# Kernel tuning notes

Measured on AMD Instinct MI355X. Metric: run time of the kernel, lower is better.

## Reference

```python
"""One inference step of a hybrid autoregressive decoder trunk (DEPTH layers) serving a prompt group and a sample group with the same weights.

Per layer:
  a = RMSNorm(x)*(1+scale1)+shift1                       (adaLN from per-sequence c)
  one combined input projection -> [HGRN2 q,f,i,g | GatedDeltaNet q,k,v,z,beta,a | branch gates a,b]
  HGRN2 branch: gated linear recurrence with state expansion, lower-bounded forget gate, output gate
  GatedDeltaNet branch: causal depthwise conv (width 4) + SiLU on q/k/v, L2-norm q/k, per-head decay, delta rule, gated RMSNorm
  merge = sigmoid(gate_a)*(o_hgrn W_a) + sigmoid(gate_b)*(o_gdn W_b); mix = merge W_o
  x = x + gate1 * RMSNorm(mix)                               (sandwich norm)
  a = RMSNorm(x)*(1+scale2)+shift2; x = x + gate2 * RMSNorm(relu(a W_up)^2 W_down)

Inputs:
  x_prompt (BATCH, SEQ, D_MODEL)            new sequences, positions 0..SEQ-1
  x_sample (DEC_BATCH, DEC_SEQ, D_MODEL)    new tokens at positions PAST_LEN..PAST_LEN+DEC_SEQ-1
  state_hgrn (DEPTH, DEC_BATCH, HG_HEADS, HG_DK, HG_DV)        HGRN2 recurrent state
  state_gdn  (DEPTH, DEC_BATCH, GDN_V_HEADS, GDN_DK, GDN_DV)   gated-delta recurrent state
  cache_conv (DEPTH, DEC_BATCH, CONV_W-1, CONV_CH)             last CONV_W-1 pre-conv q/k/v rows
  c_prompt (BATCH, D_MODEL), c_sample (DEC_BATCH, D_MODEL)     conditioning vectors
  weights with a leading DEPTH axis (lb_logits has DEPTH+1 rows)
Returns the tuple:
  y_prompt (BATCH, SEQ, D_MODEL), y_sample (DEC_BATCH, DEC_SEQ, D_MODEL),
  state_hgrn_prompt (DEPTH, BATCH, HG_HEADS, HG_DK, HG_DV),
  state_gdn_prompt (DEPTH, BATCH, GDN_V_HEADS, GDN_DK, GDN_DV),
  cache_conv_prompt (DEPTH, BATCH, CONV_W-1, CONV_CH),
  state_hgrn_sample (DEPTH, DEC_BATCH, HG_HEADS, HG_DK, HG_DV),
  state_gdn_sample (DEPTH, DEC_BATCH, GDN_V_HEADS, GDN_DK, GDN_DV),
  cache_conv_sample (DEPTH, DEC_BATCH, CONV_W-1, CONV_CH)
"""
import math
import jax
import jax.numpy as jnp
from jax import lax
import numpy as np

D_MODEL = 2048
BATCH = 4
SEQ = 2048
DEPTH = 1
DEC_BATCH = 128
DEC_SEQ = 4

HG_HEADS = 16
HG_DK = 128
HG_DV = 128
HG_CHUNK = 32
GDN_QK_HEADS = 16
GDN_V_HEADS = 32
GDN_DK = 128
GDN_DV = 128
GDN_CHUNK = 64
CONV_W = 4
D_FF = 4 * D_MODEL
NORM_EPS = 1e-6

HG_W = HG_HEADS * HG_DK
HG_VW = HG_HEADS * HG_DV
GDN_QK_W = GDN_QK_HEADS * GDN_DK
GDN_V_W = GDN_V_HEADS * GDN_DV
CONV_CH = 2 * GDN_QK_W + GDN_V_W
GDN_SCALE = GDN_DK ** -0.5
IN_SPLITS = (HG_W, HG_W, HG_VW, HG_VW, GDN_QK_W, GDN_QK_W, GDN_V_W, GDN_V_W, GDN_V_HEADS, GDN_V_HEADS, D_MODEL, D_MODEL)
N_IN = 4 * HG_W + 2 * GDN_QK_W + 2 * GDN_V_W + 2 * GDN_V_HEADS + 2 * D_MODEL


def rmsnorm(x, g):
    x32 = x.astype(jnp.float32)
    return x32 * lax.rsqrt(jnp.mean(x32 * x32, axis=-1, keepdims=True) + NORM_EPS) * g.astype(jnp.float32)


def l2norm(x):
    return x * lax.rsqrt(jnp.sum(x * x, axis=-1, keepdims=True) + NORM_EPS)


def to_chunks(x, C, n):
    B, T = x.shape[0], x.shape[1]
    x = jnp.pad(x, [(0, 0), (0, n * C - T)] + [(0, 0)] * (x.ndim - 2))
    x = x.reshape((B, n, C) + x.shape[2:])
    return jnp.moveaxis(x, (1, 3), (0, 2))


def from_chunks(x, T):
    n, B, H, C, D = x.shape
    x = jnp.moveaxis(x, (0, 2), (1, 3)).reshape(B, n * C, H, D)
    return x[:, :T]


def hgrn2_scan(q, f, inp, S0):
    """HGRN2: S_t = diag(f_t) S_{t-1} + (1-f_t) outer i_t ; o_t = S_t^T q_t (chunkwise, exact per token).
    q, f: (B,T,H,DK); inp: (B,T,H,DV); S0: (B,H,DK,DV)."""
    T = q.shape[1]
    C = min(HG_CHUNK, T)
    n = -(-T // C)
    log_f = jnp.log(f)
    k = 1.0 - f
    qc, gc, kc, ic = [to_chunks(a, C, n) for a in (q, log_f, k, inp)]
    causal = jnp.tril(jnp.ones((C, C), dtype=bool))
    ref = C // 2

    def step(S, xs):
        q_, g_, k_, i_ = xs
        G = jnp.cumsum(g_, axis=2)
        G_ref = G[:, :, ref:ref + 1]
        G_last = G[:, :, C - 1:C]
        A = jnp.einsum('bhtd,bhsd->bhts', q_ * jnp.exp(G - G_ref), k_ * jnp.exp(G_ref - G))
        A = jnp.where(causal, A, 0.0)
        o = (jnp.einsum('bhts,bhsv->bhtv', A, i_)
             + jnp.einsum('bhtd,bhdv->bhtv', q_ * jnp.exp(G), S))
        S = (jnp.exp(G_last[:, :, 0])[..., None] * S
             + jnp.einsum('bhsd,bhsv->bhdv', k_ * jnp.exp(G_last - G), i_))
        return S, o

    S, o = lax.scan(step, S0, (qc, gc, kc, ic))
    return from_chunks(o, T), S


def gdn_scan(q, k, v, log_a, beta, S0):
    """Gated delta rule: S_t = a_t (I - b_t k_t k_t^T) S_{t-1} + b_t k_t v_t^T ; o_t = S_t^T q_t
    (chunkwise WY form, exact per token). q,k: (B,T,H,DK); v: (B,T,H,DV); log_a, beta: (B,T,H)."""
    T = q.shape[1]
    C = min(GDN_CHUNK, T)
    n = -(-T // C)
    qc, kc, vc, gc, bc = [to_chunks(a, C, n) for a in (q, k, v, log_a, beta)]
    incl = jnp.tril(jnp.ones((C, C), dtype=bool))
    strict = jnp.tril(jnp.ones((C, C), dtype=bool), -1)
    eye = jnp.eye(C, dtype=jnp.float32)

    def step(S, xs):
        q_, k_, v_, g_, b_ = xs
        gam = jnp.cumsum(g_, axis=-1)
        L = jnp.exp(jnp.where(incl, gam[..., :, None] - gam[..., None, :], -jnp.inf))
        kb = k_ * b_[..., None]
        A = jnp.where(strict, jnp.einsum('bhtd,bhsd->bhts', kb, k_) * L, 0.0)
        rhs = jnp.concatenate([v_ * b_[..., None], kb * jnp.exp(gam)[..., None]], axis=-1)
        X = lax.linalg.triangular_solve(A + eye, rhs, left_side=True, lower=True, unit_diagonal=True)
        u, w = X[..., :GDN_DV], X[..., GDN_DV:]
        v_new = u - jnp.einsum('bhtd,bhdv->bhtv', w, S)
        attn = jnp.einsum('bhtd,bhsd->bhts', q_, k_) * L
        o = (jnp.einsum('bhtd,bhdv->bhtv', q_ * jnp.exp(gam)[..., None], S)
             + jnp.einsum('bhts,bhsv->bhtv', attn, v_new))
        g_last = gam[..., C - 1:C]
        S = (jnp.exp(g_last)[..., None] * S
             + jnp.einsum('bhsd,bhsv->bhdv', k_ * jnp.exp(g_last - gam)[..., None], v_new))
        return S, o

    S, o = lax.scan(step, S0, (qc, kc, vc, gc, bc))
    return from_chunks(o, T), S


def token_mixer(a, conv_buf, s_hg, s_gdn, lb, w_in, conv_w, A_log, dt_bias,
                hg_norm_g, gdn_norm_g, w_out_hg, w_out_gdn, w_o):
    B, T, _ = a.shape
    f32 = jnp.float32
    proj = jnp.matmul(a, w_in).astype(f32)
    offsets = [int(o) for o in np.cumsum(IN_SPLITS)[:-1]]
    hq, hf, hi, hg, gq, gk, gv, gz, gb, ga, gate_a, gate_b = jnp.split(proj, offsets, axis=-1)

    q_h = jax.nn.silu(hq).reshape(B, T, HG_HEADS, HG_DK)
    f_h = (lb + (1.0 - lb) * jax.nn.sigmoid(hf)).reshape(B, T, HG_HEADS, HG_DK)
    i_h = hi.reshape(B, T, HG_HEADS, HG_DV)
    o_hg, s_hg_new = hgrn2_scan(q_h, f_h, i_h, s_hg.astype(f32))
    o_hg = (rmsnorm(o_hg, hg_norm_g) * jax.nn.silu(hg.reshape(B, T, HG_HEADS, HG_DV))).reshape(B, T, HG_VW)

    u = jnp.concatenate([gq, gk, gv], axis=-1)
    ucat = jnp.concatenate([conv_buf.astype(f32), u], axis=1)
    cw = conv_w.astype(f32)
    conv = cw[0] * ucat[:, 0:T]
    for j in range(1, CONV_W):
        conv = conv + cw[j] * ucat[:, j:j + T]
    conv_buf_new = ucat[:, T:]
    conv = jax.nn.silu(conv)
    cq, ck, cv = jnp.split(conv, [GDN_QK_W, 2 * GDN_QK_W], axis=-1)
    rep = GDN_V_HEADS // GDN_QK_HEADS
    q_g = jnp.repeat(l2norm(cq.reshape(B, T, GDN_QK_HEADS, GDN_DK)), rep, axis=2) * GDN_SCALE
    k_g = jnp.repeat(l2norm(ck.reshape(B, T, GDN_QK_HEADS, GDN_DK)), rep, axis=2)
    v_g = cv.reshape(B, T, GDN_V_HEADS, GDN_DV)
    beta = jax.nn.sigmoid(gb)
    log_a = -jnp.exp(A_log.astype(f32)) * jax.nn.softplus(ga + dt_bias.astype(f32))
    o_gdn, s_gdn_new = gdn_scan(q_g, k_g, v_g, log_a, beta, s_gdn.astype(f32))
    o_gdn = (rmsnorm(o_gdn, gdn_norm_g) * jax.nn.silu(gz.reshape(B, T, GDN_V_HEADS, GDN_DV))).reshape(B, T, GDN_V_W)

    merged = (jax.nn.sigmoid(gate_a) * jnp.matmul(o_hg, w_out_hg)
              + jax.nn.sigmoid(gate_b) * jnp.matmul(o_gdn, w_out_gdn))
    return jnp.matmul(merged, w_o), conv_buf_new, s_hg_new, s_gdn_new


def run_trunk(x, c, conv_buf, st_hg, st_gdn, lb_logits, w_ada, b_ada, norm_g, w_in, conv_w,
              A_log, dt_bias, hg_norm_g, gdn_norm_g, w_out_hg, w_out_gdn, w_o, w_up, w_down):
    f32 = jnp.float32
    lbs = jnp.cumsum(jax.nn.softmax(lb_logits.astype(f32), axis=0), axis=0)
    h = x.astype(f32)
    cs = jax.nn.silu(c.astype(f32))
    new_conv, new_hg, new_gdn = [], [], []
    for l in range(DEPTH):
        mod = jnp.matmul(cs, w_ada[l]) + b_ada[l]
        sh1, sc1, g1, sh2, sc2, g2 = [m[:, None, :] for m in jnp.split(mod, 6, axis=-1)]
        a = rmsnorm(h, norm_g[l, 0]) * (1.0 + sc1) + sh1
        mix, cb, shg, sgd = token_mixer(a, conv_buf[l], st_hg[l], st_gdn[l], lbs[l], w_in[l], conv_w[l],
                                        A_log[l], dt_bias[l], hg_norm_g[l], gdn_norm_g[l],
                                        w_out_hg[l], w_out_gdn[l], w_o[l])
        h = h + g1 * rmsnorm(mix, norm_g[l, 1])
        a = rmsnorm(h, norm_g[l, 2]) * (1.0 + sc2) + sh2
        ff = jnp.matmul(jnp.square(jax.nn.relu(jnp.matmul(a, w_up[l]))), w_down[l])
        h = h + g2 * rmsnorm(ff, norm_g[l, 3])
        new_conv.append(cb)
        new_hg.append(shg)
        new_gdn.append(sgd)
    return h.astype(x.dtype), jnp.stack(new_conv), jnp.stack(new_hg), jnp.stack(new_gdn)


def setup_inputs(seed: int = 0) -> dict:
    key = jax.random.key(seed)
    ks = jax.random.split(key, 24)
    f32 = jnp.float32

    def nrm(k, shape, scale):
        return jax.random.normal(k, shape, f32) * scale

    dt = jnp.exp(jax.random.uniform(ks[14], (DEPTH, GDN_V_HEADS), f32, math.log(1e-3), math.log(1e-1)))
    return {
        "x_prompt": nrm(ks[0], (BATCH, SEQ, D_MODEL), 1.0),
        "x_sample": nrm(ks[1], (DEC_BATCH, DEC_SEQ, D_MODEL), 1.0),
        "state_hgrn": nrm(ks[2], (DEPTH, DEC_BATCH, HG_HEADS, HG_DK, HG_DV), 0.5),
        "state_gdn": nrm(ks[3], (DEPTH, DEC_BATCH, GDN_V_HEADS, GDN_DK, GDN_DV), 0.1),
        "cache_conv": nrm(ks[4], (DEPTH, DEC_BATCH, CONV_W - 1, CONV_CH), 1.0),
        "c_prompt": nrm(ks[5], (BATCH, D_MODEL), 1.0),
        "c_sample": nrm(ks[6], (DEC_BATCH, D_MODEL), 1.0),
        "lb_logits": nrm(ks[7], (DEPTH + 1, HG_W), 0.1),
        "w_ada": nrm(ks[8], (DEPTH, D_MODEL, 6 * D_MODEL), 0.5 * D_MODEL ** -0.5),
        "b_ada": nrm(ks[9], (DEPTH, 6 * D_MODEL), 0.02),
        "norm_g": 1.0 + nrm(ks[10], (DEPTH, 4, D_MODEL), 0.02),
        "w_in": nrm(ks[11], (DEPTH, D_MODEL, N_IN), D_MODEL ** -0.5),
        "conv_w": nrm(ks[12], (DEPTH, CONV_W, CONV_CH), CONV_W ** -0.5),
        "A_log": jnp.log(jax.random.uniform(ks[13], (DEPTH, GDN_V_HEADS), f32, 1.0, 16.0)),
        "dt_bias": dt + jnp.log(-jnp.expm1(-dt)),
        "hg_norm_g": 1.0 + nrm(ks[15], (DEPTH, HG_DV), 0.02),
        "gdn_norm_g": 1.0 + nrm(ks[16], (DEPTH, GDN_DV), 0.02),
        "w_out_hg": nrm(ks[17], (DEPTH, HG_VW, D_MODEL), HG_VW ** -0.5),
        "w_out_gdn": nrm(ks[18], (DEPTH, GDN_V_W, D_MODEL), GDN_V_W ** -0.5),
        "w_o": nrm(ks[19], (DEPTH, D_MODEL, D_MODEL), D_MODEL ** -0.5),
        "w_up": nrm(ks[20], (DEPTH, D_MODEL, D_FF), D_MODEL ** -0.5),
        "w_down": nrm(ks[21], (DEPTH, D_FF, D_MODEL), D_FF ** -0.5),
    }


def reference(x_prompt, x_sample, state_hgrn, state_gdn, cache_conv, c_prompt, c_sample,
              lb_logits, w_ada, b_ada, norm_g, w_in, conv_w, A_log, dt_bias, hg_norm_g, gdn_norm_g,
              w_out_hg, w_out_gdn, w_o, w_up, w_down):
    sdt = state_hgrn.dtype
    zero_conv = jnp.zeros((DEPTH, BATCH, CONV_W - 1, CONV_CH), cache_conv.dtype)
    zero_hg = jnp.zeros((DEPTH, BATCH, HG_HEADS, HG_DK, HG_DV), sdt)
    zero_gdn = jnp.zeros((DEPTH, BATCH, GDN_V_HEADS, GDN_DK, GDN_DV), state_gdn.dtype)
    y_prompt, conv_p, hg_p, gdn_p = run_trunk(
        x_prompt, c_prompt, zero_conv, zero_hg, zero_gdn, lb_logits, w_ada, b_ada, norm_g, w_in, conv_w,
        A_log, dt_bias, hg_norm_g, gdn_norm_g, w_out_hg, w_out_gdn, w_o, w_up, w_down)
    y_sample, conv_s, hg_s, gdn_s = run_trunk(
        x_sample, c_sample, cache_conv, state_hgrn, state_gdn, lb_logits, w_ada, b_ada, norm_g, w_in, conv_w,
        A_log, dt_bias, hg_norm_g, gdn_norm_g, w_out_hg, w_out_gdn, w_o, w_up, w_down)
    return (y_prompt, y_sample,
            hg_p.astype(sdt), gdn_p.astype(state_gdn.dtype), conv_p.astype(cache_conv.dtype),
            hg_s.astype(sdt), gdn_s.astype(state_gdn.dtype), conv_s.astype(cache_conv.dtype))
```

## Files before the change

kernel.hip:

```cpp
#include <hip/hip_runtime.h>
#include <hip/hip_cooperative_groups.h>
#include <cstdio>
#include <cstdint>
namespace cg = cooperative_groups;
__device__ __forceinline__ int lane_id_() { int l; asm volatile("v_mbcnt_lo_u32_b32 %0, -1, 0\n\tv_mbcnt_hi_u32_b32 %0, -1, %0" : "=v"(l)); return l; }
namespace pg8 {
#define PG8_LAS __attribute__((address_space(3)))
typedef unsigned short bf16_t;
typedef short bf16x8 __attribute__((ext_vector_type(8)));
typedef float f32x4 __attribute__((ext_vector_type(4)));
typedef unsigned u32x4 __attribute__((ext_vector_type(4)));
constexpr int BM = 256, BK = 64, HALF = 128, HTB = HALF * BK * 2  , STAGE_BYTES = 8 * HTB, NXCD = 8, WGM = 8;

__host__ __device__ __forceinline__ int lds_byte(int r, int c) { const int st = (r >> 4) * 2 + (c >> 5), rr = r & 15, cc = c & 31, ob = rr * 64 + cc * 2; return st * 1024 + (ob ^ (((ob >> 9) & 1) << 5)); }
__host__ __device__ __forceinline__ void stage_rc(int b, int& R, int& C) { const int st = b / 1024, sb = b % 1024, swz = sb ^ (((sb >> 9) & 1) << 5); R = (st >> 1) * 16 + swz / 64; C = (st & 1) * 32 + (swz % 64) / 2; }
__host__ __device__ __forceinline__ int perm32(int rho) { const int n = rho >> 4, i = rho & 15; return 8 * (i >> 2) + 4 * n + (i & 3); }

struct Unit { int pm, pn; };
struct Gemm { const bf16_t* A; const bf16_t* Bt; int lda, ldb, K; };

struct StaticOrder {
    int nM, nN, nwg, G, c;
    __host__ __device__ void init(int M, int N, int G_, int c_) { nM = M / BM; nN = N / BM; nwg = nM * nN; G = G_; c = c_; }
    __host__ __device__ bool next(int i, Unit& u) const {
        const long L = (long)i * G + c; if (L >= nwg) return false;
        int wgid = (int)L; { const int q = nwg / NXCD, r = nwg % NXCD, xcd = wgid % NXCD, off = wgid / NXCD; wgid = (xcd < r ? xcd * (q + 1) : r * (q + 1) + (xcd - r) * q) + off; }
        const int nig = WGM * nN, gid = wgid / nig, fm = gid * WGM, gsz = (nM - fm) < WGM ? (nM - fm) : WGM;
        u.pm = fm + ((wgid % nig) % gsz); u.pn = (wgid % nig) / gsz; return true;
    }
    __device__ __forceinline__ void a_ready(const Unit&) const {}
    __device__ __forceinline__ void done(const Unit&) const {}
};

__device__ __forceinline__ unsigned cvt_pk_bf16(float lo, float hi) { unsigned r; asm volatile("v_cvt_pk_bf16_f32 %0, %1, %2" : "=v"(r) : "v"(lo), "v"(hi)); return r; }

template <class Epi, class Sched, bool ALIGN_EPI = false, bool SP2 = false>
__device__ __forceinline__ void gemm_phase(PG8_LAS unsigned char* lds, const Gemm g, const Sched& S, const Epi& E, int wid_in) {
    const int wid = wid_in, lane = lane_id_(), tid = wid * 64 + lane, wr = wid >> 2, wc = wid & 3, fr = lane & 15, fq = lane >> 4;
    const int K = g.K, nt = K / BK;
    unsigned voffA[2], voffB[2];
#pragma unroll
    for (int i = 0; i < 2; ++i) { int R, C; stage_rc(tid * 16 + i * 8192, R, C); const int Rb = Epi::PERM ? ((R & ~31) + perm32(R & 31)) : R;
        voffA[i] = (unsigned)(R * g.lda + C) * 2u; voffB[i] = (unsigned)(Rb * g.ldb + C) * 2u; }
    const size_t kstep = (size_t)(BK * 2);
    const size_t hstepA = (size_t)HALF * g.lda * 2, hstepB = (size_t)HALF * g.ldb * 2;
    const size_t tstepA = 2 * hstepA, tstepB = 2 * hstepB;
    const unsigned ldsw = (unsigned)wid * 1024u;
    const int aoff = lds_byte(wr * 64 + fr, fq * 8), boff = lds_byte(wc * 32 + fr, fq * 8);
#define PG8_SA(b, h) (((b) * 2 + (h)) * HTB)
#define PG8_SB(b, h) ((4 + (b) * 2 + (h)) * HTB)
#define PG8_STAGE(bufoff, gbase, voff) do { _Pragma("unroll") for (int _i = 0; _i < 2; ++_i) \
        __builtin_amdgcn_global_load_lds((const unsigned*)((const char*)(gbase) + (voff)[_i]), (PG8_LAS unsigned*)(lds + (bufoff) + ldsw + _i * 8192), 16, 0, 0); } while (0)
#define PG8_LDA(dst, b, h) do { _Pragma("unroll") for (int m = 0; m < 4; ++m) _Pragma("unroll") for (int k = 0; k < 2; ++k) dst[m][k] = *(const PG8_LAS bf16x8*)(lds + PG8_SA(b, h) + aoff + m * 2048 + k * 1024); } while (0)
#define PG8_LDB(dst, b, h) do { _Pragma("unroll") for (int n = 0; n < 2; ++n) _Pragma("unroll") for (int k = 0; k < 2; ++k) dst[n][k] = *(const PG8_LAS bf16x8*)(lds + PG8_SB(b, h) + boff + n * 2048 + k * 1024); } while (0)
#define PG8_MMA(ai, bj, At, Bt) do { __builtin_amdgcn_s_setprio(1); _Pragma("unroll") for (int m = 0; m < 4; ++m) _Pragma("unroll") for (int n = 0; n < 2; ++n) _Pragma("unroll") for (int k = 0; k < 2; ++k) \
        acc[ai][bj][m][n] = __builtin_amdgcn_mfma_f32_16x16x32_bf16(Bt[n][k], At[m][k], acc[ai][bj][m][n], 0, 0, 0); __builtin_amdgcn_s_setprio(0); } while (0)
#define PG8_WAIT_V(n) asm volatile("s_waitcnt vmcnt(" #n ")" ::: "memory")
#define PG8_WAIT_L(n) asm volatile("s_waitcnt lgkmcnt(" #n ")" ::: "memory")
#define PG8_BAR __builtin_amdgcn_s_barrier()
#define PG8_SCHED __builtin_amdgcn_sched_barrier(0)
    Unit cur, nxt; int ui = 0;
    if (!S.next(0, cur)) return;
    f32x4 acc[2][2][4][2];
#pragma unroll
    for (int a = 0; a < 2; ++a)
#pragma unroll
        for (int b = 0; b < 2; ++b)
#pragma unroll
            for (int m = 0; m < 4; ++m)
#pragma unroll
                for (int n = 0; n < 2; ++n) acc[a][b][m][n] = (f32x4){0.f, 0.f, 0.f, 0.f};
    bf16x8 At[4][2], B0[2][2], B1[2][2];
    const char* cA = (const char*)g.A + (size_t)cur.pm * tstepA; const char* cB = (const char*)g.Bt + (size_t)cur.pn * tstepB;
    S.a_ready(cur);
    if constexpr (SP2) {
        PG8_STAGE(PG8_SB(0, 0), cB, voffB); PG8_STAGE(PG8_SB(0, 1), cB + hstepB, voffB); PG8_STAGE(PG8_SA(0, 0), cA, voffA); PG8_STAGE(PG8_SA(0, 1), cA + hstepA, voffA);
        if (wr == 1) PG8_BAR;
        PG8_WAIT_V(2); PG8_BAR;
        PG8_STAGE(PG8_SB(1, 0), cB + kstep, voffB); PG8_STAGE(PG8_SA(1, 0), cA + kstep, voffA); PG8_STAGE(PG8_SB(1, 1), cB + hstepB + kstep, voffB);
        PG8_WAIT_V(6); PG8_BAR;
    } else {
        PG8_STAGE(PG8_SB(0, 0), cB, voffB); PG8_STAGE(PG8_SA(0, 0), cA, voffA); PG8_STAGE(PG8_SB(0, 1), cB + hstepB, voffB); PG8_STAGE(PG8_SA(0, 1), cA + hstepA, voffA);
        if (wr == 1) PG8_BAR;
        PG8_WAIT_V(4); PG8_BAR;
        PG8_STAGE(PG8_SB(1, 0), cB + kstep, voffB); PG8_STAGE(PG8_SA(1, 0), cA + kstep, voffA); PG8_STAGE(PG8_SB(1, 1), cB + hstepB + kstep, voffB);
        PG8_WAIT_V(6); PG8_BAR;
    }
    for (;;) {
        const bool has_next = S.next(ui + 1, nxt);
        const char* nA = has_next ? (const char*)g.A + (size_t)nxt.pm * tstepA : cA; const char* nB = has_next ? (const char*)g.Bt + (size_t)nxt.pn * tstepB : cB;
        for (int t = 0; t < nt; t += 2) {
            const bool last = (t == nt - 2);
            const char* a1 = cA + (size_t)(t + 1) * kstep;
            const char* a2 = last ? nA : cA + (size_t)(t + 2) * kstep; const char* b2 = last ? nB : cB + (size_t)(t + 2) * kstep;
            const char* a3 = a2 + kstep; const char* b3 = b2 + kstep;
            if (last && has_next) S.a_ready(nxt);
            if constexpr (SP2) {
            PG8_LDB(B0, 0, 0); PG8_LDB(B1, 0, 1); PG8_SCHED; PG8_LDA(At, 0, 0); PG8_STAGE(PG8_SA(1, 1), a1 + hstepA, voffA);
            PG8_WAIT_V(8); PG8_WAIT_L(0); PG8_BAR; PG8_MMA(0, 0, At, B0); PG8_MMA(0, 1, At, B1); PG8_BAR; PG8_SCHED;
            PG8_LDA(At, 0, 1); PG8_STAGE(PG8_SB(0, 0), b2, voffB); PG8_STAGE(PG8_SB(0, 1), b2 + hstepB, voffB); PG8_STAGE(PG8_SA(0, 0), a2, voffA);
            PG8_WAIT_V(8); PG8_WAIT_L(0); PG8_BAR; PG8_MMA(1, 0, At, B0); PG8_MMA(1, 1, At, B1); PG8_BAR; PG8_SCHED;
            PG8_LDB(B0, 1, 0); PG8_LDB(B1, 1, 1); PG8_SCHED; PG8_LDA(At, 1, 0); PG8_STAGE(PG8_SA(0, 1), a2 + hstepA, voffA);
            PG8_WAIT_V(8); PG8_WAIT_L(0); PG8_BAR; PG8_MMA(0, 0, At, B0); PG8_MMA(0, 1, At, B1); PG8_BAR; PG8_SCHED;
            PG8_LDA(At, 1, 1); PG8_STAGE(PG8_SB(1, 0), b3, voffB); PG8_STAGE(PG8_SB(1, 1), b3 + hstepB, voffB); PG8_STAGE(PG8_SA(1, 0), a3, voffA);
            PG8_WAIT_V(8); PG8_WAIT_L(0); PG8_BAR; PG8_MMA(1, 0, At, B0); PG8_MMA(1, 1, At, B1); PG8_BAR; PG8_SCHED;
            } else {
            PG8_LDB(B0, 0, 0); PG8_SCHED; PG8_LDA(At, 0, 0); PG8_STAGE(PG8_SA(1, 1), a1 + hstepA, voffA);
            PG8_WAIT_L(8); PG8_BAR; PG8_WAIT_L(0); PG8_MMA(0, 0, At, B0); PG8_BAR; PG8_SCHED;
            PG8_LDB(B1, 0, 1); PG8_STAGE(PG8_SB(0, 0), b2, voffB);
            PG8_BAR; PG8_WAIT_L(0); PG8_MMA(0, 1, At, B1); PG8_BAR;
            PG8_LDA(At, 0, 1); PG8_STAGE(PG8_SA(0, 0), a2, voffA);
            PG8_BAR; PG8_WAIT_L(0); PG8_MMA(1, 0, At, B0); PG8_BAR; PG8_SCHED;
            PG8_STAGE(PG8_SB(0, 1), b2 + hstepB, voffB);
            PG8_WAIT_V(6); PG8_BAR; PG8_MMA(1, 1, At, B1); PG8_BAR;
            PG8_LDB(B0, 1, 0); PG8_SCHED; PG8_LDA(At, 1, 0); PG8_STAGE(PG8_SA(0, 1), a2 + hstepA, voffA);
            PG8_WAIT_L(8); PG8_BAR; PG8_WAIT_L(0); PG8_MMA(0, 0, At, B0); PG8_BAR; PG8_SCHED;
            PG8_LDB(B1, 1, 1); PG8_STAGE(PG8_SB(1, 0), b3, voffB);
            PG8_BAR; PG8_WAIT_L(0); PG8_MMA(0, 1, At, B1); PG8_BAR;
            PG8_LDA(At, 1, 1); PG8_STAGE(PG8_SA(1, 0), a3, voffA);
            PG8_BAR; PG8_WAIT_L(0); PG8_MMA(1, 0, At, B0); PG8_BAR; PG8_SCHED;
            PG8_STAGE(PG8_SB(1, 1), b3 + hstepB, voffB);
            PG8_WAIT_V(6); PG8_BAR; PG8_MMA(1, 1, At, B1); PG8_BAR;
            }
        }
        if constexpr (ALIGN_EPI) { if (wr == 0) PG8_BAR; }
        if constexpr (!Epi::AFTER_DRAIN) { E(acc, cur, wr, wc, fr, fq); S.done(cur); }
        if (!has_next) break;
#pragma unroll
        for (int a = 0; a < 2; ++a)
#pragma unroll
            for (int b = 0; b < 2; ++b)
#pragma unroll
                for (int m = 0; m < 4; ++m)
#pragma unroll
                    for (int n = 0; n < 2; ++n) acc[a][b][m][n] = (f32x4){0.f, 0.f, 0.f, 0.f};
        cur = nxt; cA = nA; cB = nB; ++ui;
        if constexpr (ALIGN_EPI) { if (wr == 1) PG8_BAR; }
    }
    PG8_WAIT_V(0);
    if constexpr (!ALIGN_EPI) { if (wr == 0) PG8_BAR; }
    PG8_BAR;
    if constexpr (Epi::AFTER_DRAIN) { E.fused(acc, cur, wr, wc, fr, fq, lds, wid, lane); S.done(cur); }
#undef PG8_SA
#undef PG8_SB
#undef PG8_STAGE
#undef PG8_LDA
#undef PG8_LDB
#undef PG8_MMA
#undef PG8_WAIT_V
#undef PG8_WAIT_L
#undef PG8_BAR
#undef PG8_SCHED
}
}


#define LAS __attribute__((address_space(3)))
typedef unsigned short bf16;
typedef float f32x4 __attribute__((ext_vector_type(4)));
typedef float f32x2 __attribute__((ext_vector_type(2)));
typedef short bf16x8 __attribute__((ext_vector_type(8)));
typedef unsigned u32x4 __attribute__((ext_vector_type(4)));
typedef unsigned u32x2 __attribute__((ext_vector_type(2)));

#ifndef REP_MASK
#define REP_MASK 0
#endif
#define NREP(k) (1 + ((REP_MASK >> (k)) & 1))
constexpr int NWAVES = 8, NTHREADS = 512;
constexpr int DM = 2048, MROWS = 8704, NPROMPT = 8192, NSEQ = 132, SEQ = 2048, DSEQ = 4;
constexpr int N_IN = 24640, N_INP = 24832, CONVCH = 8192, DFF = 8192, NADA = 12288;
constexpr float EPS = 1e-6f;
constexpr int LDS_BYTES = 147456;

enum { I_XP = 0, I_XS, I_SHG, I_SGD, I_CC, I_CP, I_CS, I_LB, I_WADA, I_BADA, I_NG, I_WIN, I_CW, I_ALOG, I_DTB, I_HGN, I_GDN, I_WOHG, I_WOGD, I_WO, I_WUP, I_WDN };
constexpr size_t O_Y = 0, O_HGP = 17825792, O_GDP = 18874368, O_CCP = 20971520, O_HGS = 21069824, O_GDS = 54624256, O_CCS = 121733120, O_END = 124878848;
constexpr size_t MiB = 1u << 20;
constexpr size_t WS_MOD = 1 * MiB, WS_BTOUT = 8 * MiB, WS_BTO = 32 * MiB, WS_BTUP = 40 * MiB, WS_BTDN = 72 * MiB, WS_BTIN = 104 * MiB, WS_A1 = 201 * MiB;
constexpr size_t WS_QHP = 235 * MiB, WS_FP = 267 * MiB, WS_IP = 331 * MiB, WS_UP = 363 * MiB, WS_GH = 491 * MiB, WS_GZ = 525 * MiB, WS_SA = 593 * MiB, WS_SB = 627 * MiB, WS_BL = 661 * MiB;
constexpr size_t WS_QHS = 664 * MiB, WS_FS = 666 * MiB, WS_IS = 670 * MiB, WS_US = 672 * MiB;
constexpr size_t WS_GREC = 680 * MiB, WS_HREC = 104 * MiB, WS_UCS = 218 * MiB, WS_O16 = 235 * MiB;
constexpr size_t WS_OA = 363 * MiB, WS_T1 = 680 * MiB, WS_MG = 748 * MiB, WS_MIX = 782 * MiB, WS_H = 850 * MiB, WS_U2 = 235 * MiB, WS_FF = 782 * MiB;
constexpr size_t WS_END = 970 * MiB;

__device__ __forceinline__ unsigned f2bf(float f) { unsigned u = __float_as_uint(f); return (u + 0x7fffu + ((u >> 16) & 1u)) >> 16; }
typedef float f32x2c_t __attribute__((ext_vector_type(2))); typedef __bf16 bf16x2c_t __attribute__((ext_vector_type(2)));
__device__ __forceinline__ unsigned pk2(float lo, float hi) { f32x2c_t v = {lo, hi}; bf16x2c_t b = __builtin_convertvector(v, bf16x2c_t); return __builtin_bit_cast(unsigned, b); }
__device__ __forceinline__ float bf2f(unsigned h) { return __uint_as_float(h << 16); }
__device__ __forceinline__ float bflo(unsigned w) { return __uint_as_float(w << 16); }
__device__ __forceinline__ float bfhi(unsigned w) { return __uint_as_float(w & 0xffff0000u); }
__device__ __forceinline__ float sigmoidf_(float x) { return __builtin_amdgcn_rcpf(1.0f + __expf(-x)); }
__device__ __forceinline__ float siluf_(float x) { return x * sigmoidf_(x); }
__device__ __forceinline__ float wave_sum(float v) {
#pragma unroll
    for (int o = 1; o < 64; o <<= 1) v += __shfl_xor(v, o);
    return v;
}
__device__ __forceinline__ float wave_sum_sw(float v) {
    v += __builtin_bit_cast(float, __builtin_amdgcn_ds_swizzle(__builtin_bit_cast(int, v), (1 << 10) | 0x1f));
    v += __builtin_bit_cast(float, __builtin_amdgcn_ds_swizzle(__builtin_bit_cast(int, v), (2 << 10) | 0x1f));
    v += __builtin_bit_cast(float, __builtin_amdgcn_ds_swizzle(__builtin_bit_cast(int, v), (4 << 10) | 0x1f));
    v += __builtin_bit_cast(float, __builtin_amdgcn_ds_swizzle(__builtin_bit_cast(int, v), (8 << 10) | 0x1f));
    v += __builtin_bit_cast(float, __builtin_amdgcn_ds_swizzle(__builtin_bit_cast(int, v), (16 << 10) | 0x1f));
    return __builtin_bit_cast(float, __builtin_amdgcn_readlane(__builtin_bit_cast(int, v), 0)) + __builtin_bit_cast(float, __builtin_amdgcn_readlane(__builtin_bit_cast(int, v), 32));
}
#define LDS_WAIT() asm volatile("s_waitcnt lgkmcnt(0)" ::: "memory")

struct Args { const float* in[22]; float* out; unsigned char* ws; int ph_lo, ph_hi; };
typedef __attribute__((address_space(4))) const unsigned char* kargp_t;
struct PA {
    kargp_t kp;
    static __device__ __forceinline__ PA get() { PA p; p.kp = (kargp_t)__builtin_amdgcn_kernarg_segment_ptr(); asm volatile("" : "+s"(p.kp)); return p; }
    __device__ __forceinline__ const float* in(int i) const { typedef const float* cfp; return ((__attribute__((address_space(4))) const cfp*)kp)[i]; }
    __device__ __forceinline__ float* out() const { typedef float* fp; return *((__attribute__((address_space(4))) const fp*)(kp + 176)); }
    __device__ __forceinline__ unsigned char* ws() const { typedef unsigned char* up; return *((__attribute__((address_space(4))) const up*)(kp + 184)); }
    __device__ __forceinline__ int ph_lo() const { return *((__attribute__((address_space(4))) const int*)(kp + 192)); }
    __device__ __forceinline__ int ph_hi() const { return *((__attribute__((address_space(4))) const int*)(kp + 196)); }
};
static_assert(sizeof(Args) == 200, "Args layout");
__device__ __forceinline__ bool ph_in(int k) { const PA p = PA::get(); return p.ph_lo() <= k && k < p.ph_hi(); }

template <int MODE> __device__ __forceinline__ float actf(float v) {
    if (MODE == 1) return siluf_(v);
    if (MODE == 2) return sigmoidf_(v);
    if (MODE == 3) { const float r = fmaxf(v, 0.f); return r * r; }
    return v;
}
template <int MODE> __device__ __forceinline__ void tile_store_bf16(const f32x4 (&acc)[2][2][4][2], bf16* base, int ld, int row0, int col0) {
#pragma unroll
    for (int ai = 0; ai < 2; ++ai)
#pragma unroll
        for (int m = 0; m < 4; ++m) {
            bf16* rowp = base + (size_t)(row0 + ai * 128 + m * 16) * ld + col0;
#pragma unroll
            for (int bj = 0; bj < 2; ++bj) {
                const f32x4 v0 = acc[ai][bj][m][0], v1 = acc[ai][bj][m][1];
                u32x4 w;
                w.x = pk2(actf<MODE>(v0[0]), actf<MODE>(v0[1])); w.y = pk2(actf<MODE>(v0[2]), actf<MODE>(v0[3]));
                w.z = pk2(actf<MODE>(v1[0]), actf<MODE>(v1[1])); w.w = pk2(actf<MODE>(v1[2]), actf<MODE>(v1[3]));
                *(u32x4*)(rowp + bj * 128) = w;
            }
        }
}
__device__ __forceinline__ void tile_store_f32(const f32x4 (&acc)[2][2][4][2], float* base, int ld, int row0, int col0) {
#pragma unroll
    for (int ai = 0; ai < 2; ++ai)
#pragma unroll
        for (int m = 0; m < 4; ++m) {
            float* rowp = base + (size_t)(row0 + ai * 128 + m * 16) * ld + col0;
#pragma unroll
            for (int bj = 0; bj < 2; ++bj) { *(f32x4*)(rowp + bj * 128) = acc[ai][bj][m][0]; *(f32x4*)(rowp + bj * 128 + 4) = acc[ai][bj][m][1]; }
        }
}

struct EpiIn {
    static constexpr bool PERM = true, AFTER_DRAIN = false;
    unsigned char* ws; const float *lbl, *alog, *dtb;
    __device__ __forceinline__ void operator()(const f32x4 (&acc)[2][2][4][2], const pg8::Unit& u, int wr, int wc, int fr, int fq) const {
        const int pn = u.pn, row0 = u.pm * 256 + wr * 64 + fr, cl = wc * 32 + 8 * fq;
        const bool smp = u.pm >= 32; const int rowq = smp ? row0 - NPROMPT : row0;
        if (pn >= 8 && pn < 16) {
            const int c0 = (pn - 8) * 256 + cl;
            float lb[2][8];
#pragma unroll
            for (int bj = 0; bj < 2; ++bj)
#pragma unroll
                for (int j = 0; j < 8; ++j) { const int c = c0 + bj * 128 + j; lb[bj][j] = sigmoidf_(lbl[c] - lbl[2048 + c]); }
#pragma unroll
            for (int ai = 0; ai < 2; ++ai)
#pragma unroll
                for (int m = 0; m < 4; ++m) {
                    float* rowp = (float*)(ws + (smp ? WS_FS : WS_FP)) + (size_t)(rowq + ai * 128 + m * 16) * 2048 + c0;
#pragma unroll
                    for (int bj = 0; bj < 2; ++bj) {
                        const f32x4 v0 = acc[ai][bj][m][0], v1 = acc[ai][bj][m][1]; f32x4 o0, o1;
#pragma unroll
                        for (int j = 0; j < 4; ++j) { o0[j] = lb[bj][j] + (1.f - lb[bj][j]) * sigmoidf_(v0[j]); o1[j] = lb[bj][4 + j] + (1.f - lb[bj][4 + j]) * sigmoidf_(v1[j]); }
                        *(f32x4*)(rowp + bj * 128) = o0; *(f32x4*)(rowp + bj * 128 + 4) = o1;
                    }
                }
            return;
        }
        if (pn == 96) {
            if (wc < 2) {
#pragma unroll
                for (int ai = 0; ai < 2; ++ai)
#pragma unroll
                    for (int m = 0; m < 4; ++m) {
                        float* rowp = (float*)(ws + WS_BL) + (size_t)(row0 + ai * 128 + m * 16) * 64 + cl;
                        const f32x4 v0 = acc[ai][0][m][0], v1 = acc[ai][0][m][1]; f32x4 o0, o1;
#pragma unroll
                        for (int j = 0; j < 4; ++j) {
                            if (wc == 0) { o0[j] = sigmoidf_(v0[j]); o1[j] = sigmoidf_(v1[j]); }
                            else { const int h0 = 8 * fq + j, h1 = 8 * fq + 4 + j; const float x0 = v0[j] + dtb[h0], x1 = v1[j] + dtb[h1];
                                   o0[j] = -expf(alog[h0]) * (fmaxf(x0, 0.f) + log1pf(expf(-fabsf(x0)))); o1[j] = -expf(alog[h1]) * (fmaxf(x1, 0.f) + log1pf(expf(-fabsf(x1)))); }
                        }
                        *(f32x4*)(rowp) = o0; *(f32x4*)(rowp + 4) = o1;
                    }
            }
            return;
        }
        size_t boff; int ld, c0, mode, rowb = row0;
        if (pn < 8)       { boff = smp ? WS_QHS : WS_QHP; ld = 2048; c0 = pn * 256; mode = 1; rowb = rowq; }
        else if (pn < 24) { boff = smp ? WS_IS : WS_IP;   ld = 2048; c0 = (pn - 16) * 256; mode = 0; rowb = rowq; }
        else if (pn < 32) { boff = WS_GH; ld = 2048; c0 = (pn - 24) * 256; mode = 1; }
        else if (pn < 64) { boff = smp ? WS_US : WS_UP;   ld = 8192; c0 = (pn - 32) * 256; mode = 0; rowb = rowq; }
        else if (pn < 80) { boff = WS_GZ; ld = 4096; c0 = (pn - 64) * 256; mode = 1; }
        else if (pn < 88) { boff = WS_SA; ld = 2048; c0 = (pn - 80) * 256; mode = 2; }
        else              { boff = WS_SB; ld = 2048; c0 = (pn - 88) * 256; mode = 2; }
        bf16* base = (bf16*)(ws + boff);
        if (mode == 0) tile_store_bf16<0>(acc, base, ld, rowb, c0 + cl);
        else if (mode == 1) tile_store_bf16<1>(acc, base, ld, rowb, c0 + cl);
        else tile_store_bf16<2>(acc, base, ld, rowb, c0 + cl);
    }
};
struct EpiOut1 {
    static constexpr bool PERM = true, AFTER_DRAIN = false;
    float* T1; const bf16* SA;
    __device__ __forceinline__ void operator()(const f32x4 (&acc)[2][2][4][2], const pg8::Unit& u, int wr, int wc, int fr, int fq) const {
        const int row0 = u.pm * 256 + wr * 64 + fr, c0 = u.pn * 256 + wc * 32 + 8 * fq;
#pragma unroll
        for (int ai = 0; ai < 2; ++ai)
#pragma unroll
            for (int m = 0; m < 4; ++m) {
                const size_t ro = (size_t)(row0 + ai * 128 + m * 16) * 2048 + c0;
#pragma unroll
                for (int bj = 0; bj < 2; ++bj) {
                    const u32x4 s = *(const u32x4*)(SA + ro + bj * 128);
                    const f32x4 v0 = acc[ai][bj][m][0], v1 = acc[ai][bj][m][1];
                    f32x4 o0 = {v0[0] * bflo(s.x), v0[1] * bfhi(s.x), v0[2] * bflo(s.y), v0[3] * bfhi(s.y)};
                    f32x4 o1 = {v1[0] * bflo(s.z), v1[1] * bfhi(s.z), v1[2] * bflo(s.w), v1[3] * bfhi(s.w)};
                    *(f32x4*)(T1 + ro + bj * 128) = o0; *(f32x4*)(T1 + ro + bj * 128 + 4) = o1;
                }
            }
    }
};
struct EpiOut2 {
    static constexpr bool PERM = true, AFTER_DRAIN = false;
    const float* T1; const bf16* SB; bf16* MG;
    __device__ __forceinline__ void operator()(const f32x4 (&acc)[2][2][4][2], const pg8::Unit& u, int wr, int wc, int fr, int fq) const {
        const int row0 = u.pm * 256 + wr * 64 + fr, c0 = u.pn * 256 + wc * 32 + 8 * fq;
#pragma unroll
        for (int ai = 0; ai < 2; ++ai)
#pragma unroll
            for (int m = 0; m < 4; ++m) {
                const size_t ro = (size_t)(row0 + ai * 128 + m * 16) * 2048 + c0;
#pragma unroll
                for (int bj = 0; bj < 2; ++bj) {
                    const u32x4 s = *(const u32x4*)(SB + ro + bj * 128);
                    const f32x4 t0 = *(const f32x4*)(T1 + ro + bj * 128), t1 = *(const f32x4*)(T1 + ro + bj * 128 + 4);
                    const f32x4 v0 = acc[ai][bj][m][0], v1 = acc[ai][bj][m][1];
                    u32x4 w;
                    w.x = pk2(t0[0] + v0[0] * bflo(s.x), t0[1] + v0[1] * bfhi(s.x)); w.y = pk2(t0[2] + v0[2] * bflo(s.y), t0[3] + v0[3] * bfhi(s.y));
                    w.z = pk2(t1[0] + v1[0] * bflo(s.z), t1[1] + v1[1] * bfhi(s.z)); w.w = pk2(t1[2] + v1[2] * bflo(s.w), t1[3] + v1[3] * bfhi(s.w));
                    *(u32x4*)(MG + ro + bj * 128) = w;
                }
            }
    }
};
struct EpiF32 {
    static constexpr bool PERM = true, AFTER_DRAIN = false;
    float* O; int ld;
    __device__ __forceinline__ void operator()(const f32x4 (&acc)[2][2][4][2], const pg8::Unit& u, int wr, int wc, int fr, int fq) const {
        tile_store_f32(acc, O, ld, u.pm * 256 + wr * 64 + fr, u.pn * 256 + wc * 32 + 8 * fq);
    }
};
struct EpiRelu2 {
    static constexpr bool PERM = true, AFTER_DRAIN = false;
    bf16* O; int ld;
    __device__ __forceinline__ void operator()(const f32x4 (&acc)[2][2][4][2], const pg8::Unit& u, int wr, int wc, int fr, int fq) const {
        tile_store_bf16<3>(acc, O, ld, u.pm * 256 + wr * 64 + fr, u.pn * 256 + wc * 32 + 8 * fq);
    }
};

__device__ __forceinline__ void transpose_item(const float* W, int N, bf16* WT, int ldk, int k0, int n0, int nrow0, LAS float* scr, int lane) {
#pragma unroll 8
    for (int i = 0; i < 32; ++i) { const int kk = 2 * i + (lane >> 5); scr[kk * 33 + (lane & 31)] = W[(size_t)(k0 + kk) * N + n0 + (lane & 31)]; }
    LDS_WAIT(); asm volatile("" ::: "memory");
    const int c = lane & 7;
#pragma unroll
    for (int j = 0; j < 4; ++j) { const int n = (lane >> 3) + 8 * j; const LAS float* s = scr + (8 * c) * 33 + n;
        u32x4 o; o.x = pk2(s[0 * 33], s[1 * 33]); o.y = pk2(s[2 * 33], s[3 * 33]); o.z = pk2(s[4 * 33], s[5 * 33]); o.w = pk2(s[6 * 33], s[7 * 33]);
        *(u32x4*)(WT + (size_t)(nrow0 + n) * ldk + k0 + 8 * c) = o; }
    LDS_WAIT(); asm volatile("" ::: "memory");
}
__device__ __forceinline__ void mod_item(const PA& a, LAS unsigned char* lds, int cb, int tid, int wid, int lane) {
    constexpr int AST = 264;
    LAS bf16* As = (LAS bf16*)lds;
    const float* cp = a.in(I_CP); const float* cs = a.in(I_CS); const float* W = a.in(I_WADA); const float* bada = a.in(I_BADA);
    float* mod = (float*)(a.ws() + WS_MOD);
    const int nt = wid & 3, mh = wid >> 2, fr = lane & 15, fq = lane >> 4, n = cb * 64 + nt * 16 + fr;
    f32x4 acc[5];
#pragma unroll
    for (int i = 0; i < 5; ++i) acc[i] = (f32x4){0.f, 0.f, 0.f, 0.f};
    for (int kc = 0; kc < 8; ++kc) {
        __syncthreads();
        for (int e = tid; e < 144 * 64; e += NTHREADS) {
            const int s = e >> 6, q = e & 63; u32x2 w = {0u, 0u};
            if (s < NSEQ) { const float* src = (s < 4 ? cp + (size_t)s * 2048 : cs + (size_t)(s - 4) * 2048) + kc * 256 + q * 4; const f32x4 x = *(const f32x4*)src;
                w.x = pk2(siluf_(x[0]), siluf_(x[1])); w.y = pk2(siluf_(x[2]), siluf_(x[3])); }
            *(LAS u32x2*)(As + s * AST + q * 4) = w;
        }
        __syncthreads();
#pragma unroll 2
        for (int ks = 0; ks < 8; ++ks) {
            const int k0 = kc * 256 + ks * 32 + 8 * fq;
            bf16x8 b;
#pragma unroll
            for (int j = 0; j < 8; ++j) b[j] = (short)f2bf(W[(size_t)(k0 + j) * NADA + n]);
#pragma unroll
            for (int i = 0; i < 5; ++i) {
                const int mt = mh * 5 + i;
                if (mt < 9) { const bf16x8 av = *(const LAS bf16x8*)(As + (mt * 16 + fr) * AST + ks * 32 + 8 * fq);
                    acc[i] = __builtin_amdgcn_mfma_f32_16x16x32_bf16(av, b, acc[i], 0, 0, 0); }
            }
        }
    }
    const float bb = bada[n];
#pragma unroll
    for (int i = 0; i < 5; ++i)
#pragma unroll
        for (int r = 0; r < 4; ++r) { const int s = (mh * 5 + i) * 16 + 4 * fq + r; if (s < NSEQ) mod[(size_t)s * NADA + n] = acc[i][r] + bb; }
}

__device__ __forceinline__ const float* xrow_ptr(const PA& a, int row) { return row < NPROMPT ? a.in(I_XP) + (size_t)row * DM : a.in(I_XS) + (size_t)(row - NPROMPT) * DM; }
__device__ __forceinline__ int seq_of_row(int row) { return row < NPROMPT ? (row >> 11) : 4 + ((row - NPROMPT) >> 2); }

__device__ __forceinline__ float ldg_agent(const float* p) { return __hip_atomic_load(p, __ATOMIC_RELAXED, __HIP_MEMORY_SCOPE_AGENT); }
__device__ __forceinline__ float xhalf_sum(float v) { return v + __shfl_xor(v, 32); }
__device__ __forceinline__ void hgrn_item(const PA& a, LAS float* wl, int b, int h, int quarter, int lane, float (&S)[64]) {
    const bf16* Qh = (const bf16*)(a.ws() + WS_QHS); const float* F = (const float*)(a.ws() + WS_FS); const bf16* Ih = (const bf16*)(a.ws() + WS_IS);
    bf16* O16 = (bf16*)(a.ws() + WS_O16);
    const int c = lane & 31, hh = lane >> 5, dv = quarter * 32 + c;
    const unsigned sidx = (unsigned)((b * 16 + h) * 128 + 64 * hh) * 128u + dv;
    LAS float* qs = wl; LAS float* fs = wl + 128;
#pragma unroll 1
    for (int t = 0; t < DSEQ; ++t) {
        const unsigned ro = (unsigned)(b * DSEQ + t) * 2048u + h * 128;
        const float q0 = bf2f(Qh[ro + lane]), q1 = bf2f(Qh[ro + 64 + lane]), f0 = F[ro + lane], f1 = F[ro + 64 + lane], iv = bf2f(Ih[ro + dv]);
        qs[lane] = q0; qs[64 + lane] = q1; fs[lane] = f0; fs[64 + lane] = f1;
        float o0 = 0.f, o1 = 0.f, o2 = 0.f, o3 = 0.f;
#pragma unroll
        for (int j4 = 0; j4 < 16; ++j4) {
            const f32x4 q4 = *(const LAS f32x4*)(qs + 64 * hh + 4 * j4), f4 = *(const LAS f32x4*)(fs + 64 * hh + 4 * j4);
            S[4 * j4 + 0] = fmaf(f4[0], S[4 * j4 + 0] - iv, iv); o0 = fmaf(q4[0], S[4 * j4 + 0], o0);
            S[4 * j4 + 1] = fmaf(f4[1], S[4 * j4 + 1] - iv, iv); o1 = fmaf(q4[1], S[4 * j4 + 1], o1);
            S[4 * j4 + 2] = fmaf(f4[2], S[4 * j4 + 2] - iv, iv); o2 = fmaf(q4[2], S[4 * j4 + 2], o2);
            S[4 * j4 + 3] = fmaf(f4[3], S[4 * j4 + 3] - iv, iv); o3 = fmaf(q4[3], S[4 * j4 + 3], o3);
        }
        const float o = xhalf_sum((o0 + o1) + (o2 + o3));
        if (hh == 0) O16[(unsigned)(NPROMPT + b * DSEQ + t) * 6144u + h * 128 + dv] = (bf16)(pk2(o, 0.f) & 0xffffu);
    }
    float* so = a.out() + O_HGS + sidx;
#pragma unroll
    for (int j = 0; j < 64; ++j) so[j * 128] = S[j];
}
__device__ __forceinline__ void gdn_item(const PA& a, LAS float* wl, int b, int vh, int quarter, int lane, float (&S)[64]) {
    const bf16* UC = (const bf16*)(a.ws() + WS_UCS); const float* BL = (const float*)(a.ws() + WS_BL);
    bf16* O16 = (bf16*)(a.ws() + WS_O16);
    const int c = lane & 31, hh = lane >> 5, dv = quarter * 32 + c, qh = vh >> 1;
    const unsigned sidx = (unsigned)((b * 32 + vh) * 128 + 64 * hh) * 128u + dv;
    LAS float* qs = wl; LAS float* ks = wl + 128;
#pragma unroll 1
    for (int t = 0; t < DSEQ; ++t) {
        const unsigned ro = (unsigned)(b * DSEQ + t) * 8192u + qh * 128, rv = (unsigned)(b * DSEQ + t) * 8192u + 4096 + vh * 128, rb = (unsigned)(NPROMPT + b * DSEQ + t) * 64u + vh;
        const float q0 = bf2f(UC[ro + lane]), q1 = bf2f(UC[ro + 64 + lane]), k0 = bf2f(UC[ro + 2048 + lane]), k1 = bf2f(UC[ro + 2048 + 64 + lane]), vv = bf2f(UC[rv + dv]);
        const float beta = ldg_agent(BL + rb), al = __expf(ldg_agent(BL + rb + 32));
        qs[lane] = q0; qs[64 + lane] = q1; ks[lane] = k0; ks[64 + lane] = k1;
        const float qk = wave_sum_sw(q0 * k0 + q1 * k1);
        float c0 = 0.f, c1 = 0.f, c2 = 0.f, c3 = 0.f, o0 = 0.f, o1 = 0.f, o2 = 0.f, o3 = 0.f;
#pragma unroll
        for (int j4 = 0; j4 < 16; ++j4) {
            const f32x4 k4 = *(const LAS f32x4*)(ks + 64 * hh + 4 * j4), q4 = *(const LAS f32x4*)(qs + 64 * hh + 4 * j4);
            c0 = fmaf(k4[0], S[4 * j4 + 0], c0); c1 = fmaf(k4[1], S[4 * j4 + 1], c1); c2 = fmaf(k4[2], S[4 * j4 + 2], c2); c3 = fmaf(k4[3], S[4 * j4 + 3], c3);
            o0 = fmaf(q4[0], S[4 * j4 + 0], o0); o1 = fmaf(q4[1], S[4 * j4 + 1], o1); o2 = fmaf(q4[2], S[4 * j4 + 2], o2); o3 = fmaf(q4[3], S[4 * j4 + 3], o3);
        }
        const float kS = xhalf_sum((c0 + c1) + (c2 + c3)), qS = xhalf_sum((o0 + o1) + (o2 + o3));
        const float dlt = beta * (vv - al * kS);
#pragma unroll
        for (int j4 = 0; j4 < 16; ++j4) {
            const f32x4 k4 = *(const LAS f32x4*)(ks + 64 * hh + 4 * j4);
            S[4 * j4 + 0] = fmaf(k4[0], dlt, al * S[4 * j4 + 0]); S[4 * j4 + 1] = fmaf(k4[1], dlt, al * S[4 * j4 + 1]);
            S[4 * j4 + 2] = fmaf(k4[2], dlt, al * S[4 * j4 + 2]); S[4 * j4 + 3] = fmaf(k4[3], dlt, al * S[4 * j4 + 3]);
        }
        if (hh == 0) O16[(unsigned)(NPROMPT + b * DSEQ + t) * 6144u + 2048 + vh * 128 + dv] = (bf16)(pk2(fmaf(al, qS, qk * dlt), 0.f) & 0xffffu);
    }
    float* so = a.out() + O_GDS + sidx;
#pragma unroll
    for (int j = 0; j < 64; ++j) so[j * 128] = S[j];
}

typedef float f32x16 __attribute__((ext_vector_type(16)));
typedef float f32x2_t __attribute__((ext_vector_type(2))); typedef __bf16 bf16x2_t __attribute__((ext_vector_type(2)));
#define MFMA32(a, b, c) __builtin_amdgcn_mfma_f32_32x32x16_bf16((a), (b), (c), 0, 0, 0)
__device__ __forceinline__ unsigned cvtpk(float lo, float hi) { f32x2_t v = {lo, hi}; bf16x2_t b = __builtin_convertvector(v, bf16x2_t); return __builtin_bit_cast(unsigned, b); }
__device__ __forceinline__ int crow_(int i, int h) { return (i & 3) + 8 * (i >> 2) + 4 * h; }
template <int S> __device__ __forceinline__ bf16x8 pack_acc(const f32x16& x) {
    u32x4 p; p.x = cvtpk(x[8 * S + 0], x[8 * S + 1]); p.y = cvtpk(x[8 * S + 2], x[8 * S + 3]); p.z = cvtpk(x[8 * S + 4], x[8 * S + 5]); p.w = cvtpk(x[8 * S + 6], x[8 * S + 7]);
    return __builtin_bit_cast(bf16x8, p);
}
__device__ __forceinline__ u32x4 afrag_rows(const LAS bf16* img, int stride, int row, int kt, int h) {
    const LAS u32x2* p = (const LAS u32x2*)(img + row * stride + 16 * kt + 4 * h);
    const u32x2 lo = p[0], hi = p[2];
    return (u32x4){lo.x, lo.y, hi.x, hi.y};
}
__device__ __forceinline__ u32x4 afrag_rows_scaled(const LAS bf16* img, int stride, int row, int kt, int h, float sc) {
    const u32x4 w = afrag_rows(img, stride, row, kt, h);
    return (u32x4){cvtpk(bflo(w.x) * sc, bfhi(w.x) * sc), cvtpk(bflo(w.y) * sc, bfhi(w.y) * sc), cvtpk(bflo(w.z) * sc, bfhi(w.z) * sc), cvtpk(bflo(w.w) * sc, bfhi(w.w) * sc)};
}
__device__ __forceinline__ int kidx_(int kt, int h, int j) { return 16 * kt + 8 * (j >> 2) + 4 * h + (j & 3); }

constexpr int GREC_BYTES = 73984;
constexpr int GR_W = 0, GR_Q = 16384, GR_K = 32768, GR_A = 49152, GR_U = 57344, GR_DEC = 73728, GR_IMG = 57344;
constexpr int HREC_BYTES = 57856;
constexpr int HR_Q = 0, HR_K = 16384, HR_A = 32768, HR_I = 40960, HR_DEC = 57344, HR_IMG = 57856;

constexpr int GP_QS = 0, GP_KS = 17408, GP_VS = 34816, GP_BG = 69632, GP_KK = 73728, GP_QK = 90368, GP_AS = 107008, GP_XL = 0, GP_ATT = 73728;
constexpr int GP_ST = 136, GP_XST = 264, GP_AST = 68, GP_KST = 65, GP_TST = 72;
__device__ __forceinline__ void gdn_prep_unit(const PA& a, LAS unsigned char* lds, int u, int tid, int wid, int lane) {
    asm volatile("" : "+v"(tid), "+v"(lane));
    unsigned char* ws = a.ws();
    const int b = u >> 9, qh = (u >> 5) & 15, c = u & 31;
    const bf16* UP = (const bf16*)(ws + WS_UP); const float* BL = (const float*)(ws + WS_BL); const float* cw = a.in(I_CW);
    LAS bf16* QS = (LAS bf16*)(lds + GP_QS); LAS bf16* KS = (LAS bf16*)(lds + GP_KS); LAS bf16* VS = (LAS bf16*)(lds + GP_VS);
    LAS float* BG = (LAS float*)(lds + GP_BG);
    LAS float* KKs = (LAS float*)(lds + GP_KK); LAS float* QKs = (LAS float*)(lds + GP_QK); LAS float* AS = (LAS float*)(lds + GP_AS);
    LAS bf16* XL = (LAS bf16*)(lds + GP_XL); LAS bf16* ATT = (LAS bf16*)(lds + GP_ATT);
    const int row0 = b * SEQ + c * 64;
    unsigned char* rec0 = ws + WS_GREC + (size_t)((b * 32 + 2 * qh) * 32 + c) * GREC_BYTES;
    for (int r0_ = 0; r0_ < NREP(20); ++r0_) {
        const int t = tid >> 3, cg = tid & 7;
#pragma unroll
        for (int m = 0; m < 2; ++m) {
            const int ch0 = m * 2048 + qh * 128 + cg * 16;
            float x[16];
#pragma unroll
            for (int e = 0; e < 16; ++e) x[e] = 0.f;
#pragma unroll
            for (int j = 0; j < 4; ++j) {
                const int tt = c * 64 + t - 3 + j;
                if (tt >= 0) {
                    const u32x4* src = (const u32x4*)(UP + (size_t)(row0 + t - 3 + j) * CONVCH + ch0);
                    const u32x4 w0 = src[0], w1 = src[1];
                    const f32x4* wp = (const f32x4*)(cw + (size_t)j * CONVCH + ch0);
                    const f32x4 c0 = wp[0], c1 = wp[1], c2 = wp[2], c3 = wp[3];
                    x[0] = fmaf(c0[0], bflo(w0.x), x[0]); x[1] = fmaf(c0[1], bfhi(w0.x), x[1]); x[2] = fmaf(c0[2], bflo(w0.y), x[2]); x[3] = fmaf(c0[3], bfhi(w0.y), x[3]);
                    x[4] = fmaf(c1[0], bflo(w0.z), x[4]); x[5] = fmaf(c1[1], bfhi(w0.z), x[5]); x[6] = fmaf(c1[2], bflo(w0.w), x[6]); x[7] = fmaf(c1[3], bfhi(w0.w), x[7]);
                    x[8] = fmaf(c2[0], bflo(w1.x), x[8]); x[9] = fmaf(c2[1], bfhi(w1.x), x[9]); x[10] = fmaf(c2[2], bflo(w1.y), x[10]); x[11] = fmaf(c2[3], bfhi(w1.y), x[11]);
                    x[12] = fmaf(c3[0], bflo(w1.z), x[12]); x[13] = fmaf(c3[1], bfhi(w1.z), x[13]); x[14] = fmaf(c3[2], bflo(w1.w), x[14]); x[15] = fmaf(c3[3], bfhi(w1.w), x[15]);
                }
            }
            float ss = 0.f;
#pragma unroll
            for (int e = 0; e < 16; ++e) { x[e] = siluf_(x[e]); ss = fmaf(x[e], x[e], ss); }
            ss += __shfl_xor(ss, 1); ss += __shfl_xor(ss, 2); ss += __shfl_xor(ss, 4);
            float r = rsqrtf(ss + EPS); if (m == 0) r *= 0.08838834764831845f;
            u32x4 o0, o1;
            o0.x = cvtpk(x[0] * r, x[1] * r); o0.y = cvtpk(x[2] * r, x[3] * r); o0.z = cvtpk(x[4] * r, x[5] * r); o0.w = cvtpk(x[6] * r, x[7] * r);
            o1.x = cvtpk(x[8] * r, x[9] * r); o1.y = cvtpk(x[10] * r, x[11] * r); o1.z = cvtpk(x[12] * r, x[13] * r); o1.w = cvtpk(x[14] * r, x[15] * r);
            LAS u32x4* dst = (LAS u32x4*)((m ? KS : QS) + t * GP_ST + cg * 16);
            dst[0] = o0; dst[1] = o1;
            asm volatile("" ::: "memory");
        }
#pragma unroll
        for (int m = 0; m < 2; ++m) {
            const int cl = cg * 32 + m * 16;
            const int ch0 = 4096 + (2 * qh) * 128 + cl;
            float x[16];
#pragma unroll
            for (int e = 0; e < 16; ++e) x[e] = 0.f;
#pragma unroll
            for (int j = 0; j < 4; ++j) {
                const int tt = c * 64 + t - 3 + j;
                if (tt >= 0) {
                    const u32x4* src = (const u32x4*)(UP + (size_t)(row0 + t - 3 + j) * CONVCH + ch0);
                    const u32x4 w0 = src[0], w1 = src[1];
                    const f32x4* wp = (const f32x4*)(cw + (size_t)j * CONVCH + ch0);
                    const f32x4 c0 = wp[0], c1 = wp[1], c2 = wp[2], c3 = wp[3];
                    x[0] = fmaf(c0[0], bflo(w0.x), x[0]); x[1] = fmaf(c0[1], bfhi(w0.x), x[1]); x[2] = fmaf(c0[2], bflo(w0.y), x[2]); x[3] = fmaf(c0[3], bfhi(w0.y), x[3]);
                    x[4] = fmaf(c1[0], bflo(w0.z), x[4]); x[5] = fmaf(c1[1], bfhi(w0.z), x[5]); x[6] = fmaf(c1[2], bflo(w0.w), x[6]); x[7] = fmaf(c1[3], bfhi(w0.w), x[7]);
                    x[8] = fmaf(c2[0], bflo(w1.x), x[8]); x[9] = fmaf(c2[1], bfhi(w1.x), x[9]); x[10] = fmaf(c2[2], bflo(w1.y), x[10]); x[11] = fmaf(c2[3], bfhi(w1.y), x[11]);
                    x[12] = fmaf(c3[0], bflo(w1.z), x[12]); x[13] = fmaf(c3[1], bfhi(w1.z), x[13]); x[14] = fmaf(c3[2], bflo(w1.w), x[14]); x[15] = fmaf(c3[3], bfhi(w1.w), x[15]);
                }
            }
#pragma unroll
            for (int e = 0; e < 16; ++e) x[e] = siluf_(x[e]);
            u32x4 o0, o1;
            o0.x = cvtpk(x[0], x[1]); o0.y = cvtpk(x[2], x[3]); o0.z = cvtpk(x[4], x[5]); o0.w = cvtpk(x[6], x[7]);
            o1.x = cvtpk(x[8], x[9]); o1.y = cvtpk(x[10], x[11]); o1.z = cvtpk(x[12], x[13]); o1.w = cvtpk(x[14], x[15]);
            LAS u32x4* dst = (LAS u32x4*)(VS + (cl >> 7) * (64 * GP_ST) + t * GP_ST + (cl & 127));
            dst[0] = o0; dst[1] = o1;
            asm volatile("" ::: "memory");
        }
        if (tid < 256) { const int vhh = tid >> 7, k = (tid >> 6) & 1, tt = tid & 63;
            BG[k * 128 + vhh * 64 + tt] = BL[(size_t)(row0 + tt) * 64 + k * 32 + 2 * qh + vhh]; }
    }
    __syncthreads(); asm volatile("" : "+v"(tid), "+v"(lane));
    if (wid < 2) {
        float g = BG[128 + wid * 64 + lane];
#pragma unroll
        for (int o = 1; o < 64; o <<= 1) { const float v = __shfl_up(g, o); if (lane >= o) g += v; }
        const float g63 = __shfl(g, 63);
        BG[256 + wid * 64 + lane] = g; BG[384 + wid * 64 + lane] = __expf(g); BG[512 + wid * 64 + lane] = __expf(g63 - g);
        if (lane == 63) *(float*)(rec0 + (size_t)wid * 32 * GREC_BYTES + GR_DEC) = __expf(g63);
    }
    {
        const int m = wid >> 2, rt = (wid >> 1) & 1, ct = wid & 1, r = lane & 31, h = lane >> 5;
        const LAS bf16* Am = (m ? QS : KS) + (32 * rt + r) * GP_ST + 8 * h; const LAS bf16* Bm = KS + (32 * ct + r) * GP_ST + 8 * h;
        f32x16 acc;
#pragma unroll
        for (int i = 0; i < 16; ++i) acc[i] = 0.f;
#pragma unroll
        for (int kt = 0; kt < 8; ++kt) acc = MFMA32(*(const LAS bf16x8*)(Am + 16 * kt), *(const LAS bf16x8*)(Bm + 16 * kt), acc);
        LAS float* dst = (m ? QKs : KKs) + 32 * ct + r;
#pragma unroll
        for (int i = 0; i < 16; ++i) dst[(32 * rt + crow_(i, h)) * GP_KST] = acc[i];
    }
    __syncthreads(); asm volatile("" : "+v"(tid), "+v"(lane));
    float att[16];
    for (int r2_ = 0; r2_ < NREP(23); ++r2_) {
        const int vhh = tid >> 8, e = tid & 255;
        const LAS float* bet = BG + vhh * 64; const LAS float* gam = BG + 256 + vhh * 64;
#pragma unroll
        for (int n = 0; n < 16; ++n) {
            const int idx = e + 256 * n, t = idx >> 6, s = idx & 63;
            const float L = (t >= s) ? __expf(gam[t] - gam[s]) : 0.f;
            AS[(vhh * 64 + t) * GP_AST + s] = (t > s) ? bet[t] * KKs[t * GP_KST + s] * L : 0.f;
            att[n] = -QKs[t * GP_KST + s] * L;
        }
#pragma unroll
        for (int n = 0; n < 4; ++n) {
            const int task = tid + 512 * n, vh2 = task >> 10, f = (task >> 6) & 15, l = task & 63, rt = f >> 3, kt = f & 7, r = l & 31, h = l >> 5;
            const u32x4 w = afrag_rows_scaled(QS, GP_ST, 32 * rt + r, kt, h, BG[384 + vh2 * 64 + 32 * rt + r]);
            *(u32x4*)(rec0 + (size_t)vh2 * 32 * GREC_BYTES + GR_Q + (f * 64 + l) * 16) = w;
        }
#pragma unroll
        for (int n = 0; n < 4; ++n) {
            const int task = tid + 512 * n, vh2 = task >> 10, f = (task >> 6) & 15, l = task & 63, dt = f >> 2, ts = f & 3, r = l & 31, h = l >> 5;
            float v[8];
#pragma unroll
            for (int j = 0; j < 8; ++j) { const int tok = kidx_(ts, h, j); v[j] = -bf2f(KS[tok * GP_ST + 32 * dt + r]) * BG[512 + vh2 * 64 + tok]; }
            *(u32x4*)(rec0 + (size_t)vh2 * 32 * GREC_BYTES + GR_K + (f * 64 + l) * 16) = (u32x4){cvtpk(v[0], v[1]), cvtpk(v[2], v[3]), cvtpk(v[4], v[5]), cvtpk(v[6], v[7])};
        }
    }
    __syncthreads(); asm volatile("" : "+v"(tid), "+v"(lane));
    {
        const int vhh = tid >> 8, e = tid & 255;
#pragma unroll
        for (int n = 0; n < 16; ++n) { const int idx = e + 256 * n, t = idx >> 6, s = idx & 63; ATT[(vhh * 64 + t) * GP_TST + s] = (bf16)(cvtpk(att[n], 0.f) & 0xffffu); }
    }
    float X[64];
    for (int r3_ = 0; r3_ < NREP(21); ++r3_) {
#pragma unroll
        for (int i = 0; i < 64; ++i) X[i] = 0.f;
        const int vhh = tid >> 8, cc = tid & 255;
        const LAS float* bet = BG + vhh * 64; const LAS float* eg = BG + 384 + vhh * 64;
        const LAS bf16* src = (cc < 128) ? (VS + vhh * (64 * GP_ST) + cc) : (KS + (cc - 128));
        const bool isw = cc >= 128;
#define GDN_SOLVE_QUARTER(QQ) \
        _Pragma("unroll 1") for (int tb = 4 * (QQ); tb < 4 * (QQ) + 4; ++tb) { \
            float rr[4]; \
            _Pragma("unroll") for (int i = 0; i < 4; ++i) { const int t = 4 * tb + i; const float bt = bet[t] * (isw ? eg[t] : 1.f); rr[i] = bf2f(src[t * GP_ST]) * bt; } \
            const LAS float* ar = AS + (vhh * 64 + 4 * tb) * GP_AST; \
            _Pragma("unroll") for (int s4 = 0; s4 < 4 * (QQ) + 4; ++s4) { \
                const f32x4 a0 = *(const LAS f32x4*)(ar + 4 * s4), a1 = *(const LAS f32x4*)(ar + GP_AST + 4 * s4), a2 = *(const LAS f32x4*)(ar + 2 * GP_AST + 4 * s4), a3 = *(const LAS f32x4*)(ar + 3 * GP_AST + 4 * s4); \
                _Pragma("unroll") for (int e = 0; e < 4; ++e) { const float x = X[4 * s4 + e]; rr[0] = fmaf(-a0[e], x, rr[0]); rr[1] = fmaf(-a1[e], x, rr[1]); rr[2] = fmaf(-a2[e], x, rr[2]); rr[3] = fmaf(-a3[e], x, rr[3]); } \
                if ((s4 & 1) == 1) asm volatile("" : "+v"(ar) : "v"(rr[0])); \
            } \
            const f32x4 d1 = *(const LAS f32x4*)(ar + GP_AST + 4 * tb), d2 = *(const LAS f32x4*)(ar + 2 * GP_AST + 4 * tb), d3 = *(const LAS f32x4*)(ar + 3 * GP_AST + 4 * tb); \
            rr[1] = fmaf(-d1[0], rr[0], rr[1]); \
            rr[2] = fmaf(-d2[0], rr[0], rr[2]); rr[2] = fmaf(-d2[1], rr[1], rr[2]); \
            rr[3] = fmaf(-d3[0], rr[0], rr[3]); rr[3] = fmaf(-d3[1], rr[1], rr[3]); rr[3] = fmaf(-d3[2], rr[2], rr[3]); \
            _Pragma("unroll") for (int j = 4 * (QQ); j < 4 * (QQ) + 4; ++j) if (j == tb) { X[4 * j] = rr[0]; X[4 * j + 1] = rr[1]; X[4 * j + 2] = rr[2]; X[4 * j + 3] = rr[3]; } \
        }
        GDN_SOLVE_QUARTER(0) GDN_SOLVE_QUARTER(1) GDN_SOLVE_QUARTER(2) GDN_SOLVE_QUARTER(3)
#undef GDN_SOLVE_QUARTER
    }
    __syncthreads(); asm volatile("" : "+v"(tid), "+v"(lane));
    {
        const int vhh = tid >> 8, cc = tid & 255; const float sg = (cc < 128) ? -1.f : 1.f;
#pragma unroll
        for (int t = 0; t < 64; ++t) XL[(vhh * 64 + t) * GP_XST + cc] = (bf16)(cvtpk(X[t] * sg, 0.f) & 0xffffu);
    }
    __syncthreads(); asm volatile("" : "+v"(tid), "+v"(lane));
    for (int r4_ = 0; r4_ < NREP(22); ++r4_) {
#pragma unroll
        for (int n = 0; n < 4; ++n) {
            const int task = tid + 512 * n, vh2 = task >> 10, f = (task >> 6) & 15, l = task & 63, rt = f >> 3, kt = f & 7, r = l & 31, h = l >> 5;
            const u32x4 w = afrag_rows(XL + vh2 * (64 * GP_XST) + 128, GP_XST, 32 * rt + r, kt, h);
            *(u32x4*)(rec0 + (size_t)vh2 * 32 * GREC_BYTES + GR_W + (f * 64 + l) * 16) = w;
        }
#pragma unroll
        for (int n = 0; n < 2; ++n) {
            const int task = tid + 512 * n, vh2 = task >> 9, f = (task >> 6) & 7, l = task & 63, slab = f >> 1, rt = f & 1, r = l & 31, h = l >> 5;
            const LAS bf16* src = XL + (vh2 * 64 + 32 * rt) * GP_XST + 32 * slab + r;
            unsigned w[8];
#pragma unroll
            for (int i2 = 0; i2 < 8; ++i2) w[i2] = (unsigned)src[crow_(2 * i2, h) * GP_XST] | ((unsigned)src[crow_(2 * i2 + 1, h) * GP_XST] << 16);
            u32x4* dst = (u32x4*)(rec0 + (size_t)vh2 * 32 * GREC_BYTES + GR_U + (f * 64 + l) * 32);
            dst[0] = (u32x4){w[0], w[1], w[2], w[3]}; dst[1] = (u32x4){w[4], w[5], w[6], w[7]};
        }
#pragma unroll
        for (int n = 0; n < 2; ++n) {
            const int task = tid + 512 * n, vh2 = task >> 9, f = (task >> 6) & 7, l = task & 63, rt = f >> 2, ts = f & 3, r = l & 31, h = l >> 5;
            const u32x4 w = afrag_rows(ATT + vh2 * (64 * GP_TST), GP_TST, 32 * rt + r, ts, h);
            *(u32x4*)(rec0 + (size_t)vh2 * 32 * GREC_BYTES + GR_A + (f * 64 + l) * 16) = w;
        }
    }
    __syncthreads(); asm volatile("" : "+v"(tid), "+v"(lane));
}

constexpr int HP_QT = 0, HP_KT = 17408, HP_QH = 34816, HP_KH = 52224, HP_IS = 69632, HP_GS = 87040, HP_AT = 90112;
__device__ __forceinline__ void hgrn_prep_unit(const PA& a, LAS unsigned char* lds, int u, int tid, int wid, int lane) {
    asm volatile("" : "+v"(tid), "+v"(lane));
    unsigned char* ws = a.ws();
    const int b = u >> 9, hd = (u >> 5) & 15, c = u & 31;
    const bf16* QhP = (const bf16*)(ws + WS_QHP); const float* FP = (const float*)(ws + WS_FP); const bf16* IP = (const bf16*)(ws + WS_IP);
    LAS bf16* QT = (LAS bf16*)(lds + HP_QT); LAS bf16* KT = (LAS bf16*)(lds + HP_KT); LAS bf16* QH = (LAS bf16*)(lds + HP_QH); LAS bf16* KH = (LAS bf16*)(lds + HP_KH);
    LAS bf16* IS = (LAS bf16*)(lds + HP_IS); LAS float* GS = (LAS float*)(lds + HP_GS); LAS bf16* AT = (LAS bf16*)(lds + HP_AT);
    const int row0 = b * SEQ + c * 64;
    unsigned char* rec = ws + WS_HREC + (size_t)((b * 16 + hd) * 32 + c) * HREC_BYTES;
    {
        const int d = tid & 127, tq = tid >> 7;
        float G[16], qv[16], kv[16];
        const size_t base = (size_t)(row0 + 16 * tq) * 2048 + hd * 128 + d;
        float run = 0.f;
#pragma unroll
        for (int j = 0; j < 16; ++j) { const float f = FP[base + (size_t)j * 2048]; run += __logf(f); G[j] = run; kv[j] = 1.f - f; qv[j] = bf2f(QhP[base + (size_t)j * 2048]);
            IS[(16 * tq + j) * GP_ST + d] = IP[base + (size_t)j * 2048]; }
        GS[256 + tq * 128 + d] = run;
        __syncthreads(); asm volatile("" : "+v"(tid), "+v"(lane));
        float off = 0.f;
#pragma unroll
        for (int q = 0; q < 3; ++q) if (q < tq) off += GS[256 + q * 128 + d];
        if (tq == 2) GS[128 + d] = off + G[0];
        if (tq == 3) { const float g63 = off + G[15]; GS[d] = g63; *(float*)(rec + HR_DEC + d * 4) = __expf(g63); }
        __syncthreads(); asm volatile("" : "+v"(tid), "+v"(lane));
        const float gref = GS[128 + d], g63 = GS[d];
#pragma unroll
        for (int j = 0; j < 16; ++j) {
            const float g = off + G[j]; const int t = 16 * tq + j;
            QT[t * GP_ST + d] = (bf16)(cvtpk(qv[j] * __expf(g - gref), 0.f) & 0xffffu);
            KT[t * GP_ST + d] = (bf16)(cvtpk(kv[j] * __expf(gref - g), 0.f) & 0xffffu);
            QH[t * GP_ST + d] = (bf16)(cvtpk(qv[j] * __expf(g), 0.f) & 0xffffu);
            KH[t * GP_ST + d] = (bf16)(cvtpk(kv[j] * __expf(g63 - g), 0.f) & 0xffffu);
        }
    }
    __syncthreads(); asm volatile("" : "+v"(tid), "+v"(lane));
    if (wid < 4) {
        const int rt = wid >> 1, ct = wid & 1, r = lane & 31, h = lane >> 5;
        const LAS bf16* Am = QT + (32 * rt + r) * GP_ST + 8 * h; const LAS bf16* Bm = KT + (32 * ct + r) * GP_ST + 8 * h;
        f32x16 acc;
#pragma unroll
        for (int i = 0; i < 16; ++i) acc[i] = 0.f;
#pragma unroll
        for (int kt = 0; kt < 8; ++kt) acc = MFMA32(*(const LAS bf16x8*)(Am + 16 * kt), *(const LAS bf16x8*)(Bm + 16 * kt), acc);
#pragma unroll
        for (int i = 0; i < 16; ++i) { const int t = 32 * rt + crow_(i, h), s = 32 * ct + r; AT[t * GP_TST + s] = (bf16)(cvtpk(t >= s ? acc[i] : 0.f, 0.f) & 0xffffu); }
    } else {
        const int t2 = tid - 256;
#pragma unroll
        for (int n = 0; n < 4; ++n) { const int task = t2 + 256 * n, f = task >> 6, l = task & 63, rt = f >> 3, kt = f & 7, r = l & 31, h = l >> 5;
            *(u32x4*)(rec + HR_Q + (f * 64 + l) * 16) = afrag_rows(QH, GP_ST, 32 * rt + r, kt, h); }
    }
    __syncthreads(); asm volatile("" : "+v"(tid), "+v"(lane));
    {
#pragma unroll
        for (int n = 0; n < 2; ++n) {
            const int task = tid + 512 * n, f = task >> 6, l = task & 63, dt = f >> 2, ts = f & 3, r = l & 31, h = l >> 5;
            unsigned short v[8];
#pragma unroll
            for (int j = 0; j < 8; ++j) v[j] = KH[kidx_(ts, h, j) * GP_ST + 32 * dt + r];
            *(u32x4*)(rec + HR_K + (f * 64 + l) * 16) = (u32x4){(unsigned)v[0] | ((unsigned)v[1] << 16), (unsigned)v[2] | ((unsigned)v[3] << 16), (unsigned)v[4] | ((unsigned)v[5] << 16), (unsigned)v[6] | ((unsigned)v[7] << 16)};
        }
#pragma unroll
        for (int n = 0; n < 2; ++n) {
            const int task = tid + 512 * n, f = task >> 6, l = task & 63, slab = f >> 2, ts = f & 3, r = l & 31, h = l >> 5;
            unsigned short v[8];
#pragma unroll
            for (int j = 0; j < 8; ++j) v[j] = IS[kidx_(ts, h, j) * GP_ST + 32 * slab + r];
            *(u32x4*)(rec + HR_I + (f * 64 + l) * 16) = (u32x4){(unsigned)v[0] | ((unsigned)v[1] << 16), (unsigned)v[2] | ((unsigned)v[3] << 16), (unsigned)v[4] | ((unsigned)v[5] << 16), (unsigned)v[6] | ((unsigned)v[7] << 16)};
        }
        {
            const int f = tid >> 6, l = tid & 63, rt = f >> 2, ts = f & 3, r = l & 31, h = l >> 5;
            *(u32x4*)(rec + HR_A + (f * 64 + l) * 16) = afrag_rows(AT, GP_TST, 32 * rt + r, ts, h);
        }
    }
    __syncthreads(); asm volatile("" : "+v"(tid), "+v"(lane));
}

template <int NP> __device__ __forceinline__ void stage_image(LAS unsigned char* lds, const unsigned char* rec, unsigned nbytes, int tid) {
    unsigned off0 = (unsigned)tid * 16u; asm volatile("" : "+v"(off0));
    u32x4 v[NP];
#pragma unroll
    for (int i = 0; i < NP; ++i) { if (i * (NTHREADS * 16) + (NTHREADS * 16) <= (int)nbytes || off0 + i * (NTHREADS * 16) < nbytes) v[i] = *(const u32x4*)(rec + i * (NTHREADS * 16) + off0); }
    __syncthreads();
#pragma unroll
    for (int i = 0; i < NP; ++i) { if (i * (NTHREADS * 16) + (NTHREADS * 16) <= (int)nbytes || off0 + i * (NTHREADS * 16) < nbytes) *(LAS u32x4*)(lds + i * (NTHREADS * 16) + off0) = v[i]; }
    __syncthreads();
}
#define LFRAG(off) (*(const LAS bf16x8*)(lds + (off)))
__device__ __forceinline__ void gdn_seq_block(const PA& a, LAS unsigned char* lds, int u, int tid, int wid, int lane) {
    unsigned char* ws = a.ws();
    const int b = u >> 5, vh = u & 31, slab = wid;
    bf16* O16 = (bf16*)(ws + WS_O16);
    f32x16 S[4];
#pragma unroll
    for (int d = 0; d < 4; ++d)
#pragma unroll
        for (int i = 0; i < 16; ++i) S[d][i] = 0.f;
    for (int c = 0; c < 32; ++c) {
        const unsigned char* rec = ws + WS_GREC + (size_t)((b * 32 + vh) * 32 + c) * GREC_BYTES;
        stage_image<7>(lds, rec, GR_IMG, tid);
        asm volatile("" : "+v"(lane));
        const int r = lane & 31, h = lane >> 5;
        if (wid < 4) {
            const float dec = ldg_agent((const float*)(rec + GR_DEC));
            f32x16 P1[2], P2[2];
#pragma unroll
            for (int rt = 0; rt < 2; ++rt) {
                const u32x4* up = (const u32x4*)(rec + GR_U + ((slab * 2 + rt) * 64 + lane) * 32);
                const u32x4 u0 = up[0], u1 = up[1];
                P1[rt][0] = bflo(u0.x); P1[rt][1] = bfhi(u0.x); P1[rt][2] = bflo(u0.y); P1[rt][3] = bfhi(u0.y); P1[rt][4] = bflo(u0.z); P1[rt][5] = bfhi(u0.z); P1[rt][6] = bflo(u0.w); P1[rt][7] = bfhi(u0.w);
                P1[rt][8] = bflo(u1.x); P1[rt][9] = bfhi(u1.x); P1[rt][10] = bflo(u1.y); P1[rt][11] = bfhi(u1.y); P1[rt][12] = bflo(u1.z); P1[rt][13] = bfhi(u1.z); P1[rt][14] = bflo(u1.w); P1[rt][15] = bfhi(u1.w);
#pragma unroll
                for (int i = 0; i < 16; ++i) P2[rt][i] = 0.f;
            }
#pragma unroll
            for (int d = 0; d < 4; ++d) {
                const bf16x8 b0 = pack_acc<0>(S[d]), b1 = pack_acc<1>(S[d]);
#pragma unroll
                for (int rt = 0; rt < 2; ++rt) {
                    P1[rt] = MFMA32(LFRAG(GR_W + ((rt * 8 + 2 * d) * 64 + lane) * 16), b0, P1[rt]);     P2[rt] = MFMA32(LFRAG(GR_Q + ((rt * 8 + 2 * d) * 64 + lane) * 16), b0, P2[rt]);
                    P1[rt] = MFMA32(LFRAG(GR_W + ((rt * 8 + 2 * d + 1) * 64 + lane) * 16), b1, P1[rt]); P2[rt] = MFMA32(LFRAG(GR_Q + ((rt * 8 + 2 * d + 1) * 64 + lane) * 16), b1, P2[rt]);
                }
                __builtin_amdgcn_sched_barrier(0);
            }
            const bf16x8 bv0 = pack_acc<0>(P1[0]), bv1 = pack_acc<1>(P1[0]), bv2 = pack_acc<0>(P1[1]), bv3 = pack_acc<1>(P1[1]);
#pragma unroll
            for (int rt = 0; rt < 2; ++rt) {
                P2[rt] = MFMA32(LFRAG(GR_A + ((rt * 4 + 0) * 64 + lane) * 16), bv0, P2[rt]); P2[rt] = MFMA32(LFRAG(GR_A + ((rt * 4 + 1) * 64 + lane) * 16), bv1, P2[rt]);
                P2[rt] = MFMA32(LFRAG(GR_A + ((rt * 4 + 2) * 64 + lane) * 16), bv2, P2[rt]); P2[rt] = MFMA32(LFRAG(GR_A + ((rt * 4 + 3) * 64 + lane) * 16), bv3, P2[rt]);
                __builtin_amdgcn_sched_barrier(0);
            }
            {
                bf16* op = O16 + (size_t)(b * SEQ + c * 64) * 6144 + 2048 + vh * 128 + 32 * slab + r;
#pragma unroll
                for (int rt = 0; rt < 2; ++rt)
#pragma unroll
                    for (int i = 0; i < 16; ++i) op[(size_t)(32 * rt + crow_(i, h)) * 6144] = (bf16)(cvtpk(P2[rt][i], 0.f) & 0xffffu);
            }
#pragma unroll
            for (int d = 0; d < 4; ++d) {
#pragma unroll
                for (int i = 0; i < 16; ++i) S[d][i] *= dec;
                S[d] = MFMA32(LFRAG(GR_K + ((d * 4 + 0) * 64 + lane) * 16), bv0, S[d]); S[d] = MFMA32(LFRAG(GR_K + ((d * 4 + 1) * 64 + lane) * 16), bv1, S[d]);
                S[d] = MFMA32(LFRAG(GR_K + ((d * 4 + 2) * 64 + lane) * 16), bv2, S[d]); S[d] = MFMA32(LFRAG(GR_K + ((d * 4 + 3) * 64 + lane) * 16), bv3, S[d]);
                __builtin_amdgcn_sched_barrier(0);
            }
        }
    }
    if (wid < 4) {
        asm volatile("" : "+v"(lane)); const int r = lane & 31, h = lane >> 5;
        float* so = a.out() + O_GDP + (size_t)((b * 32 + vh) * 128) * 128 + 32 * slab + r;
#pragma unroll
        for (int d = 0; d < 4; ++d)
#pragma unroll
            for (int i = 0; i < 16; ++i) so[(size_t)(32 * d + crow_(i, h)) * 128] = S[d][i];
    }
    __syncthreads();
}
__device__ __forceinline__ void hgrn_seq_block(const PA& a, LAS unsigned char* lds, int u, int tid, int wid, int lane) {
    unsigned char* ws = a.ws();
    const int b = u >> 4, hd = u & 15, slab = wid;
    bf16* O16 = (bf16*)(ws + WS_O16);
    f32x16 S[4];
#pragma unroll
    for (int d = 0; d < 4; ++d)
#pragma unroll
        for (int i = 0; i < 16; ++i) S[d][i] = 0.f;
    for (int c = 0; c < 32; ++c) {
        const unsigned char* rec = ws + WS_HREC + (size_t)((b * 16 + hd) * 32 + c) * HREC_BYTES;
        stage_image<8>(lds, rec, HR_IMG, tid);
        asm volatile("" : "+v"(lane));
        const int r = lane & 31, h = lane >> 5;
        if (wid < 4) {
            f32x16 o[2];
#pragma unroll
            for (int rt = 0; rt < 2; ++rt)
#pragma unroll
                for (int i = 0; i < 16; ++i) o[rt][i] = 0.f;
#pragma unroll
            for (int d = 0; d < 4; ++d) {
                const bf16x8 b0 = pack_acc<0>(S[d]), b1 = pack_acc<1>(S[d]);
#pragma unroll
                for (int rt = 0; rt < 2; ++rt) { o[rt] = MFMA32(LFRAG(HR_Q + ((rt * 8 + 2 * d) * 64 + lane) * 16), b0, o[rt]); o[rt] = MFMA32(LFRAG(HR_Q + ((rt * 8 + 2 * d + 1) * 64 + lane) * 16), b1, o[rt]); }
                __builtin_amdgcn_sched_barrier(0);
            }
            const bf16x8 i0 = LFRAG(HR_I + ((slab * 4 + 0) * 64 + lane) * 16), i1 = LFRAG(HR_I + ((slab * 4 + 1) * 64 + lane) * 16), i2 = LFRAG(HR_I + ((slab * 4 + 2) * 64 + lane) * 16), i3 = LFRAG(HR_I + ((slab * 4 + 3) * 64 + lane) * 16);
#pragma unroll
            for (int rt = 0; rt < 2; ++rt) {
                o[rt] = MFMA32(LFRAG(HR_A + ((rt * 4 + 0) * 64 + lane) * 16), i0, o[rt]); o[rt] = MFMA32(LFRAG(HR_A + ((rt * 4 + 1) * 64 + lane) * 16), i1, o[rt]);
                o[rt] = MFMA32(LFRAG(HR_A + ((rt * 4 + 2) * 64 + lane) * 16), i2, o[rt]); o[rt] = MFMA32(LFRAG(HR_A + ((rt * 4 + 3) * 64 + lane) * 16), i3, o[rt]);
                __builtin_amdgcn_sched_barrier(0);
            }
            {
                bf16* op = O16 + (size_t)(b * SEQ + c * 64) * 6144 + hd * 128 + 32 * slab + r;
#pragma unroll
                for (int rt = 0; rt < 2; ++rt)
#pragma unroll
                    for (int i = 0; i < 16; ++i) op[(size_t)(32 * rt + crow_(i, h)) * 6144] = (bf16)(cvtpk(o[rt][i], 0.f) & 0xffffu);
            }
            const LAS float* dec = (const LAS float*)(lds + HR_DEC);
#pragma unroll
            for (int d = 0; d < 4; ++d) {
#pragma unroll
                for (int i4 = 0; i4 < 4; ++i4) { const f32x4 dv = *(const LAS f32x4*)(dec + 32 * d + 8 * i4 + 4 * h);
#pragma unroll
                    for (int e = 0; e < 4; ++e) S[d][4 * i4 + e] *= dv[e]; }
                S[d] = MFMA32(LFRAG(HR_K + ((d * 4 + 0) * 64 + lane) * 16), i0, S[d]); S[d] = MFMA32(LFRAG(HR_K + ((d * 4 + 1) * 64 + lane) * 16), i1, S[d]);
                S[d] = MFMA32(LFRAG(HR_K + ((d * 4 + 2) * 64 + lane) * 16), i2, S[d]); S[d] = MFMA32(LFRAG(HR_K + ((d * 4 + 3) * 64 + lane) * 16), i3, S[d]);
                __builtin_amdgcn_sched_barrier(0);
            }
        }
    }
    if (wid < 4) {
        asm volatile("" : "+v"(lane)); const int r = lane & 31, h = lane >> 5;
        float* so = a.out() + O_HGP + (size_t)((b * 16 + hd) * 128) * 128 + 32 * slab + r;
#pragma unroll
        for (int d = 0; d < 4; ++d)
#pragma unroll
            for (int i = 0; i < 16; ++i) so[(size_t)(32 * d + crow_(i, h)) * 128] = S[d][i];
    }
    __syncthreads();
}

#define XB_TMO      128
#define XB_XCNT(j)  (256  + 64 * (j))
#define XB_XSUB(j)  (1280 + 64 * (j))
#define XB_XGEN(j)  (2304 + 64 * (j))
#define XB_TOP      3328
#define XB_TOPGEN   3392
#define XCD_BAR_WORDS 3456
#define XB_SPIN_CAP (1u << 18)
__device__ __forceinline__ unsigned xb_ld(unsigned* p)              { return __hip_atomic_load(p, __ATOMIC_RELAXED, __HIP_MEMORY_SCOPE_AGENT); }
__device__ __forceinline__ unsigned xb_add(unsigned* p, unsigned v) { return __hip_atomic_fetch_add(p, v, __ATOMIC_RELAXED, __HIP_MEMORY_SCOPE_AGENT); }
__device__ __forceinline__ unsigned xb_xcc_id() { return (unsigned)__builtin_amdgcn_s_getreg((3 << 11) | 20) & 0xFu; }
#define XB_SPIN(cond, bar) do { unsigned _sp = 0; while (cond) { __builtin_amdgcn_s_sleep(1); \
    if ((++_sp & 255u) == 0u) { if (xb_ld(&(bar)[XB_TMO])) break; if (_sp > XB_SPIN_CAP) { atomicAdd(&(bar)[XB_TMO], 1u); break; } } } } while (0)
__device__ __forceinline__ void xcd_barrier_complete(unsigned* bar, unsigned x, unsigned G, unsigned& nloc, unsigned& nx) {
    unsigned sum, cnt, mine, sp = 0u;
    for (;;) {
        sum = 0u; cnt = 0u; mine = 0u;
#pragma unroll
        for (unsigned j = 0; j < 16; ++j) { const unsigned c = xb_ld(&bar[XB_XCNT(j)]); sum += c; cnt += (c > 0u) ? 1u : 0u; mine = (j == x) ? c : mine; }
        if (sum == G) break;
        __builtin_amdgcn_s_sleep(1);
        if ((++sp & 255u) == 0u) { if (xb_ld(&bar[XB_TMO])) break; if (sp > XB_SPIN_CAP) { atomicAdd(&bar[XB_TMO], 1u); break; } }
    }
    nloc = mine > 0u ? mine : 1u; nx = cnt > 0u ? cnt : 1u;
}
__device__ __forceinline__ void xcd_barrier(unsigned* bar, unsigned x, volatile LAS unsigned* st, int tid, unsigned G) {
    asm volatile("s_waitcnt vmcnt(0)" ::: "memory");
    __syncthreads();
    if (tid == 0) {
        __builtin_amdgcn_s_waitcnt(0);
        unsigned nloc = st[0], nx = st[1];
        if (nloc == 0u) { xcd_barrier_complete(bar, x, G, nloc, nx); st[0] = nloc; st[1] = nx; }
        const unsigned old = xb_add(&bar[XB_XSUB(x)], 1u);
        const unsigned gen = old / nloc;
        if (old + 1u == (gen + 1u) * nloc) {
            __builtin_amdgcn_fence(__ATOMIC_RELEASE, "agent");
            asm volatile("s_waitcnt vmcnt(0)" ::: "memory");
            const unsigned og = xb_add(&bar[XB_TOP], 1u);
            const unsigned tg = og / nx;
            if (og + 1u == (tg + 1u) * nx) xb_add(&bar[XB_TOPGEN], 1u);
            else XB_SPIN(xb_ld(&bar[XB_TOPGEN]) == tg, bar);
            __builtin_amdgcn_fence(__ATOMIC_ACQUIRE, "agent");
            xb_add(&bar[XB_XGEN(x)], 1u);
            asm volatile("s_waitcnt vmcnt(0)" ::: "memory");
        } else {
            XB_SPIN(xb_ld(&bar[XB_XGEN(x)]) == gen, bar);
            __builtin_amdgcn_fence(__ATOMIC_ACQUIRE, "agent");
            asm volatile("s_waitcnt vmcnt(0)" ::: "memory");
        }
    }
    __syncthreads();
}
constexpr int CW_WORK = 64;
constexpr int CW_BAR = 4096;
constexpr size_t CTL_ZERO_BYTES = 65536;
constexpr int LDS_ST_OFF = LDS_BYTES - 64;

__global__ void __launch_bounds__(NTHREADS, 2) fwd(Args args_unused) {
    extern __shared__ __attribute__((aligned(16))) unsigned char lds_raw[];
    LAS unsigned char* lds = (LAS unsigned char*)lds_raw;
    const int wid = __builtin_amdgcn_readfirstlane(threadIdx.x >> 6);
    const int G = gridDim.x, bx = blockIdx.x;
    const int vcu = (G % 8 == 0) ? (bx % 8) * (G / 8) + bx / 8 : bx;
    const int gw = vcu * NWAVES + wid, NGW = G * NWAVES;
    volatile LAS unsigned* bst = (volatile LAS unsigned*)(lds + LDS_ST_OFF);
    const unsigned xcc = xb_xcc_id();
    { const PA a0 = PA::get(); const int l0 = lane_id_(); if (wid == 0 && l0 < 2) bst[l0] = 0u;
      if (a0.ph_hi() - a0.ph_lo() > 1 && wid == 0 && l0 == 0) (void)xb_add((unsigned*)a0.ws() + CW_BAR + XB_XCNT(xcc), 1u); }
    __syncthreads();
#ifndef PH_MASK
#define PH_MASK 0xffff
#endif
#define IN(k) (((PH_MASK >> (k)) & 1) && ph_in(k))
#define SEAM(k) do { if (IN(k) && IN((k) + 1)) { if ((k) == 0) cg::this_grid().sync(); \
    else { const PA ab = PA::get(); xcd_barrier((unsigned*)ab.ws() + CW_BAR, xcc, bst, wid * 64 + lane_id_(), (unsigned)G); } } } while (0)

    if (IN(0)) for (int rep_ = 0; rep_ < NREP(0); ++rep_) { if (rep_) { const PA ab = PA::get(); xcd_barrier((unsigned*)ab.ws() + CW_BAR, xcc, bst, wid * 64 + lane_id_(), (unsigned)G); }
        const PA a = PA::get(); unsigned char* ws = a.ws(); const int lane = lane_id_(), tid = wid * 64 + lane; (void)tid;
        for (int cb = vcu; cb < NADA / 64; cb += G) mod_item(a, lds, cb, tid, wid, lane);
        __syncthreads();
        LAS float* scr = (LAS float*)(lds + wid * 16384);
        constexpr int I0 = 32 * 770, I1 = 32 * 64, I2 = 64 * 64, I3 = 32 * 64, I4 = 32 * 256, I5 = 128 * 64, NIT = I0 + I1 + I2 + I3 + I4 + I5;
        bf16* BtIn = (bf16*)(ws + WS_BTIN); bf16* BtOut = (bf16*)(ws + WS_BTOUT); bf16* BtO = (bf16*)(ws + WS_BTO); bf16* BtUp = (bf16*)(ws + WS_BTUP); bf16* BtDn = (bf16*)(ws + WS_BTDN);
        for (int it = gw; it < NIT; it += NGW) {
            int r = it;
            if (r < I0) { const int kb = r / 770, nb = r % 770, n0 = nb * 32; const int nd = n0 < 20480 ? n0 : (n0 < 20544 ? n0 - 20480 + 24576 : n0 - 64);
                transpose_item(a.in(I_WIN), N_IN, BtIn, 2048, kb * 64, n0, nd, scr, lane); continue; } r -= I0;
            if (r < I1) { transpose_item(a.in(I_WOHG), 2048, BtOut, 6144, (r / 64) * 64, (r % 64) * 32, (r % 64) * 32, scr, lane); continue; } r -= I1;
            if (r < I2) { transpose_item(a.in(I_WOGD), 2048, BtOut + 2048, 6144, (r / 64) * 64, (r % 64) * 32, (r % 64) * 32, scr, lane); continue; } r -= I2;
            if (r < I3) { transpose_item(a.in(I_WO), 2048, BtO, 2048, (r / 64) * 64, (r % 64) * 32, (r % 64) * 32, scr, lane); continue; } r -= I3;
            if (r < I4) { transpose_item(a.in(I_WUP), 8192, BtUp, 2048, (r / 256) * 64, (r % 256) * 32, (r % 256) * 32, scr, lane); continue; } r -= I4;
            transpose_item(a.in(I_WDN), 2048, BtDn, 8192, (r / 64) * 64, (r % 64) * 32, (r % 64) * 32, scr, lane);
        }
        { u32x4* z = (u32x4*)(BtIn + (size_t)N_IN * 2048); const int nz = (N_INP - N_IN) * 2048 * 2 / 16;
          for (int i = vcu * NTHREADS + tid; i < nz; i += G * NTHREADS) z[i] = (u32x4){0u, 0u, 0u, 0u}; }
    }
    SEAM(0);
    if (IN(1)) for (int rep_ = 0; rep_ < NREP(1); ++rep_) { if (rep_) { const PA ab = PA::get(); xcd_barrier((unsigned*)ab.ws() + CW_BAR, xcc, bst, wid * 64 + lane_id_(), (unsigned)G); }
        const PA a = PA::get(); unsigned char* ws = a.ws(); const int lane = lane_id_(), tid = wid * 64 + lane; (void)tid;
        const float* mod = (const float*)(ws + WS_MOD); const float* ng = a.in(I_NG); bf16* A1 = (bf16*)(ws + WS_A1);
        for (int row = gw; row < MROWS; row += NGW) {
            const f32x4* xr = (const f32x4*)xrow_ptr(a, row) + lane; const float* md = mod + (size_t)seq_of_row(row) * NADA;
            f32x4 v[8]; float ss = 0.f;
#pragma unroll
            for (int j = 0; j < 8; ++j) { v[j] = xr[64 * j]; ss += (v[j][0] * v[j][0] + v[j][1] * v[j][1]) + (v[j][2] * v[j][2] + v[j][3] * v[j][3]); }
            const float r = rsqrtf(wave_sum(ss) * (1.f / DM) + EPS);
            u32x2* o = (u32x2*)(A1 + (size_t)row * DM) + lane;
#pragma unroll
            for (int j = 0; j < 8; ++j) { const int c = 4 * lane + 256 * j; const f32x4 g = *(const f32x4*)(ng + c), sh = *(const f32x4*)(md + c), sc = *(const f32x4*)(md + 2048 + c);
                f32x4 y; _Pragma("unroll") for (int e = 0; e < 4; ++e) y[e] = v[j][e] * r * g[e] * (1.f + sc[e]) + sh[e];
                o[64 * j] = (u32x2){pk2(y[0], y[1]), pk2(y[2], y[3])}; }
        }
    }
    SEAM(1);
    if (IN(2)) for (int rep_ = 0; rep_ < NREP(2); ++rep_) { if (rep_) { const PA ab = PA::get(); xcd_barrier((unsigned*)ab.ws() + CW_BAR, xcc, bst, wid * 64 + lane_id_(), (unsigned)G); }
        const PA a = PA::get(); unsigned char* ws = a.ws(); const int lane = lane_id_(), tid = wid * 64 + lane; (void)tid;
        pg8::Gemm g{(const bf16*)(ws + WS_A1), (const bf16*)(ws + WS_BTIN), 2048, 2048, 2048}; pg8::StaticOrder S; S.init(MROWS, N_INP, G, bx);
        EpiIn E{ws, a.in(I_LB), a.in(I_ALOG), a.in(I_DTB)};
        pg8::gemm_phase<EpiIn, pg8::StaticOrder, true, true>(lds, g, S, E, wid);
    }
    SEAM(2);
    if (IN(3)) for (int rep_ = 0; rep_ < NREP(3); ++rep_) { if (rep_) { const PA ab = PA::get(); xcd_barrier((unsigned*)ab.ws() + CW_BAR, xcc, bst, wid * 64 + lane_id_(), (unsigned)G); }
        const PA a = PA::get(); unsigned char* ws = a.ws(); const int lane = lane_id_(), tid = wid * 64 + lane; (void)tid;
#ifndef NO_GP
        for (int rr_ = 0; rr_ < NREP(16); ++rr_) for (int u = bx; u < 2048; u += G) gdn_prep_unit(a, lds, u, tid, wid, lane);
#endif
#ifndef NO_HP
        for (int rr_ = 0; rr_ < NREP(17); ++rr_) for (int u = bx; u < 2048; u += G) hgrn_prep_unit(a, lds, u, tid, wid, lane);
#endif
        { const bf16* US = (const bf16*)(ws + WS_US); bf16* UCS = (bf16*)(ws + WS_UCS); const float* cw = a.in(I_CW); const float* cc = a.in(I_CC);
          for (int it = gw; it < 512 * 16; it += NGW) {
            const int row = it >> 4, g = it & 15, c = g * 512 + 8 * lane, t = row & 3, b = row >> 2;
            float x[8];
#pragma unroll
            for (int e = 0; e < 8; ++e) x[e] = 0.f;
#pragma unroll
            for (int j = 0; j < 4; ++j) {
                const int tt = t - 3 + j; float u[8];
                if (tt >= 0) { const u32x4 w = *(const u32x4*)(US + (size_t)(row - 3 + j) * CONVCH + c);
                    u[0] = bflo(w.x); u[1] = bfhi(w.x); u[2] = bflo(w.y); u[3] = bfhi(w.y); u[4] = bflo(w.z); u[5] = bfhi(w.z); u[6] = bflo(w.w); u[7] = bfhi(w.w); }
                else { const f32x4* cp = (const f32x4*)(cc + ((size_t)b * 3 + (3 + tt)) * CONVCH + c); const f32x4 w0 = cp[0], w1 = cp[1];
                    u[0] = w0[0]; u[1] = w0[1]; u[2] = w0[2]; u[3] = w0[3]; u[4] = w1[0]; u[5] = w1[1]; u[6] = w1[2]; u[7] = w1[3]; }
                const f32x4* wp = (const f32x4*)(cw + (size_t)j * CONVCH + c); const f32x4 c0 = wp[0], c1 = wp[1];
                x[0] = fmaf(c0[0], u[0], x[0]); x[1] = fmaf(c0[1], u[1], x[1]); x[2] = fmaf(c0[2], u[2], x[2]); x[3] = fmaf(c0[3], u[3], x[3]);
                x[4] = fmaf(c1[0], u[4], x[4]); x[5] = fmaf(c1[1], u[5], x[5]); x[6] = fmaf(c1[2], u[6], x[6]); x[7] = fmaf(c1[3], u[7], x[7]);
            }
            float ss = 0.f;
#pragma unroll
            for (int e = 0; e < 8; ++e) { x[e] = siluf_(x[e]); ss = fmaf(x[e], x[e], ss); }
            if (g < 8) { ss += __shfl_xor(ss, 1); ss += __shfl_xor(ss, 2); ss += __shfl_xor(ss, 4); ss += __shfl_xor(ss, 8);
                float r = rsqrtf(ss + EPS); if (g < 4) r *= 0.08838834764831845f;
#pragma unroll
                for (int e = 0; e < 8; ++e) x[e] *= r; }
            *(u32x4*)(UCS + (size_t)row * CONVCH + c) = (u32x4){pk2(x[0], x[1]), pk2(x[2], x[3]), pk2(x[4], x[5]), pk2(x[6], x[7])};
          }
          const bf16* UPr = (const bf16*)(ws + WS_UP);
          for (int i = vcu * NTHREADS + tid; i < (12 + 384) * (CONVCH / 8); i += G * NTHREADS) {
            const int rr = i / (CONVCH / 8), c = (i % (CONVCH / 8)) * 8; const bf16* src; float* dst;
            if (rr < 12) { const int b = rr / 3, j = rr % 3; src = UPr + (size_t)(b * SEQ + SEQ - 3 + j) * CONVCH + c; dst = a.out() + O_CCP + (size_t)rr * CONVCH + c; }
            else { const int r2 = rr - 12, b = r2 / 3, j = r2 % 3; src = US + (size_t)(b * DSEQ + 1 + j) * CONVCH + c; dst = a.out() + O_CCS + (size_t)r2 * CONVCH + c; }
            const u32x4 w = *(const u32x4*)src;
            ((f32x4*)dst)[0] = (f32x4){bflo(w.x), bfhi(w.x), bflo(w.y), bfhi(w.y)}; ((f32x4*)dst)[1] = (f32x4){bflo(w.z), bfhi(w.z), bflo(w.w), bfhi(w.w)};
          } }
    }
    SEAM(3);
    if (IN(4)) for (int rep_ = 0; rep_ < NREP(4); ++rep_) { if (rep_) { const PA ab = PA::get(); xcd_barrier((unsigned*)ab.ws() + CW_BAR, xcc, bst, wid * 64 + lane_id_(), (unsigned)G); }
        const PA a = PA::get(); unsigned char* ws = a.ws(); const int lane = lane_id_(), tid = wid * 64 + lane; (void)tid;
        for (int rr_ = 0; rr_ < NREP(19); ++rr_) {
#ifndef NO_GS
        if (bx < 128) gdn_seq_block(a, lds, bx, tid, wid, lane);
#endif
#ifndef NO_HS
        if (bx >= 128 && bx < 192) hgrn_seq_block(a, lds, bx - 128, tid, wid, lane);
#endif
        }
        LAS float* wl = (LAS float*)(lds + wid * 4096);
        unsigned* ctr = (unsigned*)ws + CW_WORK + rep_;
        constexpr int NI_HS = 8192, NI_GS = 16384;
#define SAMPLE_LOAD(itv, SS) do { const int ln_ = lane_id_(); const bool gd_ = (itv) < NI_GS; const int r_ = gd_ ? (itv) : (itv) - NI_GS; \
            const float* s0_ = (gd_ ? a.in(I_SGD) : a.in(I_SHG)) + (size_t)(((r_ >> 2) * 128 + 64 * (ln_ >> 5)) * 128 + 32 * (r_ & 3) + (ln_ & 31)); \
            _Pragma("unroll") for (int j = 0; j < 64; ++j) SS[j] = s0_[j * 128]; } while (0)
#define SAMPLE_RUN(itv, SS) do { const int ln = lane_id_(); if ((itv) < NI_GS) gdn_item(a, wl, (itv) >> 7, ((itv) >> 2) & 31, (itv) & 3, ln, SS); \
            else { const int r = (itv) - NI_GS; hgrn_item(a, wl, r >> 6, (r >> 2) & 15, r & 3, ln, SS); } } while (0)
        {
            volatile LAS int* tk = (volatile LAS int*)(lds + LDS_ST_OFF + 16);
            for (;;) {
                __syncthreads();
                if (wid == 0 && lane_id_() == 0) tk[0] = (int)atomicAdd(ctr, 16u);
                __syncthreads();
                const int base = __builtin_amdgcn_readfirstlane(tk[0]);
                if (base >= NI_HS + NI_GS) break;
                const int i0 = base + 2 * wid, i1 = i0 + 1;
                float Sa[64], Sb[64];
                SAMPLE_LOAD(i0, Sa); SAMPLE_LOAD(i1, Sb);
                SAMPLE_RUN(i0, Sa);
                SAMPLE_RUN(i1, Sb);
            }
        }
#undef SAMPLE_RUN
#undef SAMPLE_LOAD
    }
    SEAM(4);
    if (IN(5)) for (int rep_ = 0; rep_ < NREP(5); ++rep_) { if (rep_) { const PA ab = PA::get(); xcd_barrier((unsigned*)ab.ws() + CW_BAR, xcc, bst, wid * 64 + lane_id_(), (unsigned)G); }
        const PA a = PA::get(); unsigned char* ws = a.ws(); const int lane = lane_id_(), tid = wid * 64 + lane; (void)tid;
        const bf16* O16 = (const bf16*)(ws + WS_O16); bf16* OA = (bf16*)(ws + WS_OA); const bf16* Gh = (const bf16*)(ws + WS_GH); const bf16* Gz = (const bf16*)(ws + WS_GZ);
        for (int row = gw; row < MROWS; row += NGW) {
            const u32x4* op = (const u32x4*)(O16 + (size_t)row * 6144) + lane; u32x4* dp = (u32x4*)(OA + (size_t)row * 6144) + lane;
            const u32x4* ghp = (const u32x4*)(Gh + (size_t)row * 2048) + lane; const u32x4* gzp = (const u32x4*)(Gz + (size_t)row * 4096) + lane;
#pragma unroll
            for (int kg = 0; kg < 3; ++kg) {
                u32x4 ov[4], gv[4];
#pragma unroll
                for (int k4 = 0; k4 < 4; ++k4) { const int k = 4 * kg + k4; ov[k4] = op[64 * k]; gv[k4] = kg == 0 ? ghp[64 * k] : gzp[64 * (k - 4)]; }
                const f32x4* np = (const f32x4*)((kg == 0 ? a.in(I_HGN) : a.in(I_GDN)) + 8 * (lane & 15)); const f32x4 n0 = np[0], n1 = np[1];
#pragma unroll
                for (int k4 = 0; k4 < 4; ++k4) {
                    const int k = 4 * kg + k4;
                    float o[8] = {bflo(ov[k4].x), bfhi(ov[k4].x), bflo(ov[k4].y), bfhi(ov[k4].y), bflo(ov[k4].z), bfhi(ov[k4].z), bflo(ov[k4].w), bfhi(ov[k4].w)};
                    const float g[8] = {bflo(gv[k4].x), bfhi(gv[k4].x), bflo(gv[k4].y), bfhi(gv[k4].y), bflo(gv[k4].z), bfhi(gv[k4].z), bflo(gv[k4].w), bfhi(gv[k4].w)};
                    float ss = 0.f;
#pragma unroll
                    for (int e = 0; e < 8; ++e) ss = fmaf(o[e], o[e], ss);
                    ss += __shfl_xor(ss, 1); ss += __shfl_xor(ss, 2); ss += __shfl_xor(ss, 4); ss += __shfl_xor(ss, 8);
                    const float r = rsqrtf(ss * (1.f / 128.f) + EPS);
                    dp[64 * k] = (u32x4){pk2(o[0] * r * n0[0] * g[0], o[1] * r * n0[1] * g[1]), pk2(o[2] * r * n0[2] * g[2], o[3] * r * n0[3] * g[3]),
                                         pk2(o[4] * r * n1[0] * g[4], o[5] * r * n1[1] * g[5]), pk2(o[6] * r * n1[2] * g[6], o[7] * r * n1[3] * g[7])};
                }
                asm volatile("" ::: "memory");
            }
        }
    }
    SEAM(5);
    if (IN(6)) for (int rep_ = 0; rep_ < NREP(6); ++rep_) { if (rep_) { const PA ab = PA::get(); xcd_barrier((unsigned*)ab.ws() + CW_BAR, xcc, bst, wid * 64 + lane_id_(), (unsigned)G); }
        const PA a = PA::get(); unsigned char* ws = a.ws(); const int lane = lane_id_(), tid = wid * 64 + lane; (void)tid;
        pg8::Gemm g{(const bf16*)(ws + WS_OA), (const bf16*)(ws + WS_BTOUT), 6144, 6144, 2048}; pg8::StaticOrder S; S.init(MROWS, 2048, G, bx);
        EpiOut1 E{(float*)(ws + WS_T1), (const bf16*)(ws + WS_SA)};
        pg8::gemm_phase<EpiOut1, pg8::StaticOrder, true, true>(lds, g, S, E, wid);
    }
    SEAM(6);
    if (IN(7)) for (int rep_ = 0; rep_ < NREP(7); ++rep_) { if (rep_) { const PA ab = PA::get(); xcd_barrier((unsigned*)ab.ws() + CW_BAR, xcc, bst, wid * 64 + lane_id_(), (unsigned)G); }
        const PA a = PA::get(); unsigned char* ws = a.ws(); const int lane = lane_id_(), tid = wid * 64 + lane; (void)tid;
        pg8::Gemm g{(const bf16*)(ws + WS_OA) + 2048, (const bf16*)(ws + WS_BTOUT) + 2048, 6144, 6144, 4096}; pg8::StaticOrder S; S.init(MROWS, 2048, G, bx);
        EpiOut2 E{(const float*)(ws + WS_T1), (const bf16*)(ws + WS_SB), (bf16*)(ws + WS_MG)};
        pg8::gemm_phase<EpiOut2, pg8::StaticOrder, true, true>(lds, g, S, E, wid);
    }
    SEAM(7);
    if (IN(8)) for (int rep_ = 0; rep_ < NREP(8); ++rep_) { if (rep_) { const PA ab = PA::get(); xcd_barrier((unsigned*)ab.ws() + CW_BAR, xcc, bst, wid * 64 + lane_id_(), (unsigned)G); }
        const PA a = PA::get(); unsigned char* ws = a.ws(); const int lane = lane_id_(), tid = wid * 64 + lane; (void)tid;
        pg8::Gemm g{(const bf16*)(ws + WS_MG), (const bf16*)(ws + WS_BTO), 2048, 2048, 2048}; pg8::StaticOrder S; S.init(MROWS, 2048, G, bx);
        EpiF32 E{(float*)(ws + WS_MIX), 2048};
        pg8::gemm_phase<EpiF32, pg8::StaticOrder, true, true>(lds, g, S, E, wid);
    }
    SEAM(8);
    if (IN(9)) for (int rep_ = 0; rep_ < NREP(9); ++rep_) { if (rep_) { const PA ab = PA::get(); xcd_barrier((unsigned*)ab.ws() + CW_BAR, xcc, bst, wid * 64 + lane_id_(), (unsigned)G); }
        const PA a = PA::get(); unsigned char* ws = a.ws(); const int lane = lane_id_(), tid = wid * 64 + lane; (void)tid;
        const float* mod = (const float*)(ws + WS_MOD); const float* ng = a.in(I_NG); bf16* A1 = (bf16*)(ws + WS_A1); const float* MIX = (const float*)(ws + WS_MIX); float* H = (float*)(ws + WS_H);
        for (int row = gw; row < MROWS; row += NGW) {
            const f32x4* xr = (const f32x4*)xrow_ptr(a, row) + lane; const f32x4* mr = (const f32x4*)(MIX + (size_t)row * DM) + lane; const float* md = mod + (size_t)seq_of_row(row) * NADA;
            f32x4 v[8]; float ss = 0.f;
#pragma unroll
            for (int j = 0; j < 8; ++j) { v[j] = mr[64 * j]; ss += (v[j][0] * v[j][0] + v[j][1] * v[j][1]) + (v[j][2] * v[j][2] + v[j][3] * v[j][3]); }
            const float r1 = rsqrtf(wave_sum(ss) * (1.f / DM) + EPS);
            f32x4* ho = (f32x4*)(H + (size_t)row * DM) + lane; float s2 = 0.f;
#pragma unroll
            for (int j = 0; j < 8; ++j) { const int c = 4 * lane + 256 * j; const f32x4 g = *(const f32x4*)(ng + 2048 + c), g1 = *(const f32x4*)(md + 4096 + c), x = xr[64 * j];
                _Pragma("unroll") for (int e = 0; e < 4; ++e) { v[j][e] = x[e] + g1[e] * (v[j][e] * r1 * g[e]); s2 += v[j][e] * v[j][e]; }
                ho[64 * j] = v[j]; }
            const float r2 = rsqrtf(wave_sum(s2) * (1.f / DM) + EPS);
            u32x2* o = (u32x2*)(A1 + (size_t)row * DM) + lane;
#pragma unroll
            for (int j = 0; j < 8; ++j) { const int c = 4 * lane + 256 * j; const f32x4 g = *(const f32x4*)(ng + 4096 + c), sh = *(const f32x4*)(md + 6144 + c), sc = *(const f32x4*)(md + 8192 + c);
                f32x4 y; _Pragma("unroll") for (int e = 0; e < 4; ++e) y[e] = v[j][e] * r2 * g[e] * (1.f + sc[e]) + sh[e];
                o[64 * j] = (u32x2){pk2(y[0], y[1]), pk2(y[2], y[3])}; }
        }
    }
    SEAM(9);
    if (IN(10)) for (int rep_ = 0; rep_ < NREP(10); ++rep_) { if (rep_) { const PA ab = PA::get(); xcd_barrier((unsigned*)ab.ws() + CW_BAR, xcc, bst, wid * 64 + lane_id_(), (unsigned)G); }
        const PA a = PA::get(); unsigned char* ws = a.ws(); const int lane = lane_id_(), tid = wid * 64 + lane; (void)tid;
        pg8::Gemm g{(const bf16*)(ws + WS_A1), (const bf16*)(ws + WS_BTUP), 2048, 2048, 2048}; pg8::StaticOrder S; S.init(MROWS, DFF, G, bx);
        EpiRelu2 E{(bf16*)(ws + WS_U2), DFF};
        pg8::gemm_phase<EpiRelu2, pg8::StaticOrder, true, true>(lds, g, S, E, wid);
    }
    SEAM(10);
    if (IN(11)) for (int rep_ = 0; rep_ < NREP(11); ++rep_) { if (rep_) { const PA ab = PA::get(); xcd_barrier((unsigned*)ab.ws() + CW_BAR, xcc, bst, wid * 64 + lane_id_(), (unsigned)G); }
        const PA a = PA::get(); unsigned char* ws = a.ws(); const int lane = lane_id_(), tid = wid * 64 + lane; (void)tid;
        pg8::Gemm g{(const bf16*)(ws + WS_U2), (const bf16*)(ws + WS_BTDN), DFF, DFF, DFF}; pg8::StaticOrder S; S.init(MROWS, 2048, G, bx);
        EpiF32 E{(float*)(ws + WS_FF), 2048};
        pg8::gemm_phase<EpiF32, pg8::StaticOrder, true, true>(lds, g, S, E, wid);
    }
    SEAM(11);
    if (IN(12)) for (int rep_ = 0; rep_ < NREP(12); ++rep_) { if (rep_) { const PA ab = PA::get(); xcd_barrier((unsigned*)ab.ws() + CW_BAR, xcc, bst, wid * 64 + lane_id_(), (unsigned)G); }
        const PA a = PA::get(); unsigned char* ws = a.ws(); const int lane = lane_id_(), tid = wid * 64 + lane; (void)tid;
        const float* mod = (const float*)(ws + WS_MOD); const float* ng = a.in(I_NG); const float* FF = (const float*)(ws + WS_FF); const float* H = (const float*)(ws + WS_H);
        for (int row = gw; row < MROWS; row += NGW) {
            const f32x4* fr_ = (const f32x4*)(FF + (size_t)row * DM) + lane; const f32x4* hr = (const f32x4*)(H + (size_t)row * DM) + lane; const float* md = mod + (size_t)seq_of_row(row) * NADA;
            f32x4 v[8]; float ss = 0.f;
#pragma unroll
            for (int j = 0; j < 8; ++j) { v[j] = fr_[64 * j]; ss += (v[j][0] * v[j][0] + v[j][1] * v[j][1]) + (v[j][2] * v[j][2] + v[j][3] * v[j][3]); }
            const float r = rsqrtf(wave_sum(ss) * (1.f / DM) + EPS);
            f32x4* yo = (f32x4*)(a.out() + O_Y + (size_t)row * DM) + lane;
#pragma unroll
            for (int j = 0; j < 8; ++j) { const int c = 4 * lane + 256 * j; const f32x4 g = *(const f32x4*)(ng + 6144 + c), g2 = *(const f32x4*)(md + 10240 + c), h = hr[64 * j];
                f32x4 y; _Pragma("unroll") for (int e = 0; e < 4; ++e) y[e] = h[e] + g2[e] * (v[j][e] * r * g[e]);
                yo[64 * j] = y; }
        }
    }
#undef IN
#undef SEAM
}

constexpr int N_PHASES = 13;
extern "C" void kernel_launch(void* const* d_in, const int* in_sizes, int n_in, void* d_out, int out_size, void* d_ws, size_t ws_size, hipStream_t stream) {
    static int grid = 0;
    if (grid == 0) {
        if (n_in != 22 || (size_t)out_size != O_END || ws_size < WS_END) { fprintf(stderr, "kernel_launch: unexpected shapes: n_in %d out %d ws %zu\n", n_in, out_size, ws_size); grid = -1; return; }
        int dev = 0, cus = 0, per_cu = 0;
        if (hipGetDevice(&dev) != hipSuccess || hipDeviceGetAttribute(&cus, hipDeviceAttributeMultiprocessorCount, dev) != hipSuccess) { grid = -1; return; }
        if (hipFuncSetAttribute((const void*)fwd, hipFuncAttributeMaxDynamicSharedMemorySize, LDS_BYTES) != hipSuccess) { fprintf(stderr, "kernel_launch: hipFuncSetAttribute failed\n"); grid = -1; return; }
        if (hipOccupancyMaxActiveBlocksPerMultiprocessor(&per_cu, (const void*)fwd, NTHREADS, LDS_BYTES) != hipSuccess || per_cu < 1) { fprintf(stderr, "kernel_launch: occupancy query says %d\n", per_cu); (void)hipGetLastError(); per_cu = 1; }
        grid = cus;
    }
    if (grid < 0) return;
    if (hipMemsetAsync(d_ws, 0, CTL_ZERO_BYTES, stream) != hipSuccess) { fprintf(stderr, "kernel_launch: memset failed\n"); return; }
    Args a{};
    for (int i = 0; i < 22; ++i) a.in[i] = (const float*)d_in[i];
    a.out = (float*)d_out; a.ws = (unsigned char*)d_ws;
#ifdef MULTI_LAUNCH
    for (int p = 0; p < N_PHASES; ++p) { a.ph_lo = p; a.ph_hi = p + 1; hipLaunchKernelGGL(fwd, dim3(grid), dim3(NTHREADS), LDS_BYTES, stream, a); }
#else
    a.ph_lo = 0; a.ph_hi = N_PHASES;
    void* args[] = {&a};
    hipError_t e = hipLaunchCooperativeKernel((const void*)fwd, dim3(grid), dim3(NTHREADS), args, LDS_BYTES, stream);
    if (e != hipSuccess) fprintf(stderr, "cooperative launch failed: %s (grid %d)\n", hipGetErrorString(e), grid);
#endif
}
```

Before: 2.905 ms.

## Split-K the sample-row tail GEMMs and restructure GDN conv and solve loops

The tail GEMMs (out-projection, W_o, W_down) get a custom tile order. The prompt rows keep whole-K tiles, while the 512 sample rows are split-K across 16 slices written to float32 slabs. The slabs are reduced in the following norm or merge phases, which lets more workgroups share the small sample tiles. The two out-projection GEMMs are fused into one pass with a combined gating epilogue. Separately, the GDN conv loop is reorganised to reuse loaded rows and weights across four timesteps, the triangular solve preloads its right-hand side, and the HGRN work-queue counter is indexed per repetition. The cost is extra slab traffic and reduction work, plus larger workspace use.

```diff
diff --git a/kernel.hip b/kernel.hip
--- a/kernel.hip
+++ b/kernel.hip
@@ -16,17 +16,17 @@
 __host__ __device__ __forceinline__ void stage_rc(int b, int& R, int& C) { const int st = b / 1024, sb = b % 1024, swz = sb ^ (((sb >> 9) & 1) << 5); R = (st >> 1) * 16 + swz / 64; C = (st & 1) * 32 + (swz % 64) / 2; }
 __host__ __device__ __forceinline__ int perm32(int rho) { const int n = rho >> 4, i = rho & 15; return 8 * (i >> 2) + 4 * n + (i & 3); }
 
-struct Unit { int pm, pn; };
+struct Unit { int pm, pn, k0, nt, kind; };
 struct Gemm { const bf16_t* A; const bf16_t* Bt; int lda, ldb, K; };
 
 struct StaticOrder {
-    int nM, nN, nwg, G, c;
-    __host__ __device__ void init(int M, int N, int G_, int c_) { nM = M / BM; nN = N / BM; nwg = nM * nN; G = G_; c = c_; }
+    int nM, nN, nwg, G, c, ntk;
+    __host__ __device__ void init(int M, int N, int G_, int c_, int K_) { nM = M / BM; nN = N / BM; nwg = nM * nN; G = G_; c = c_; ntk = K_ / BK; }
     __host__ __device__ bool next(int i, Unit& u) const {
         const long L = (long)i * G + c; if (L >= nwg) return false;
         int wgid = (int)L; { const int q = nwg / NXCD, r = nwg % NXCD, xcd = wgid % NXCD, off = wgid / NXCD; wgid = (xcd < r ? xcd * (q + 1) : r * (q + 1) + (xcd - r) * q) + off; }
         const int nig = WGM * nN, gid = wgid / nig, fm = gid * WGM, gsz = (nM - fm) < WGM ? (nM - fm) : WGM;
-        u.pm = fm + ((wgid % nig) % gsz); u.pn = (wgid % nig) / gsz; return true;
+        u.pm = fm + ((wgid % nig) % gsz); u.pn = (wgid % nig) / gsz; u.k0 = 0; u.nt = ntk; u.kind = 0; return true;
     }
     __device__ __forceinline__ void a_ready(const Unit&) const {}
     __device__ __forceinline__ void done(const Unit&) const {}
@@ -37,7 +37,6 @@
 template <class Epi, class Sched, bool ALIGN_EPI = false, bool SP2 = false>
 __device__ __forceinline__ void gemm_phase(PG8_LAS unsigned char* lds, const Gemm g, const Sched& S, const Epi& E, int wid_in) {
     const int wid = wid_in, lane = lane_id_(), tid = wid * 64 + lane, wr = wid >> 2, wc = wid & 3, fr = lane & 15, fq = lane >> 4;
-    const int K = g.K, nt = K / BK;
     unsigned voffA[2], voffB[2];
 #pragma unroll
     for (int i = 0; i < 2; ++i) { int R, C; stage_rc(tid * 16 + i * 8192, R, C); const int Rb = Epi::PERM ? ((R & ~31) + perm32(R & 31)) : R;
@@ -71,7 +70,7 @@
 #pragma unroll
                 for (int n = 0; n < 2; ++n) acc[a][b][m][n] = (f32x4){0.f, 0.f, 0.f, 0.f};
     bf16x8 At[4][2], B0[2][2], B1[2][2];
-    const char* cA = (const char*)g.A + (size_t)cur.pm * tstepA; const char* cB = (const char*)g.Bt + (size_t)cur.pn * tstepB;
+    const char* cA = (const char*)g.A + (size_t)cur.pm * tstepA + (size_t)cur.k0 * 2; const char* cB = (const char*)g.Bt + (size_t)cur.pn * tstepB + (size_t)cur.k0 * 2;
     S.a_ready(cur);
     if constexpr (SP2) {
         PG8_STAGE(PG8_SB(0, 0), cB, voffB); PG8_STAGE(PG8_SB(0, 1), cB + hstepB, voffB); PG8_STAGE(PG8_SA(0, 0), cA, voffA); PG8_STAGE(PG8_SA(0, 1), cA + hstepA, voffA);
@@ -88,7 +87,8 @@
     }
     for (;;) {
         const bool has_next = S.next(ui + 1, nxt);
-        const char* nA = has_next ? (const char*)g.A + (size_t)nxt.pm * tstepA : cA; const char* nB = has_next ? (const char*)g.Bt + (size_t)nxt.pn * tstepB : cB;
+        const char* nA = has_next ? (const char*)g.A + (size_t)nxt.pm * tstepA + (size_t)nxt.k0 * 2 : cA; const char* nB = has_next ? (const char*)g.Bt + (size_t)nxt.pn * tstepB + (size_t)nxt.k0 * 2 : cB;
+        const int nt = cur.nt;
         for (int t = 0; t < nt; t += 2) {
             const bool last = (t == nt - 2);
             const char* a1 = cA + (size_t)(t + 1) * kstep;
@@ -181,6 +181,7 @@
 constexpr size_t WS_QHS = 664 * MiB, WS_FS = 666 * MiB, WS_IS = 670 * MiB, WS_US = 672 * MiB;
 constexpr size_t WS_GREC = 680 * MiB, WS_HREC = 104 * MiB, WS_UCS = 218 * MiB, WS_O16 = 235 * MiB;
 constexpr size_t WS_OA = 363 * MiB, WS_T1 = 680 * MiB, WS_MG = 748 * MiB, WS_MIX = 782 * MiB, WS_H = 850 * MiB, WS_U2 = 235 * MiB, WS_FF = 782 * MiB;
+constexpr size_t WS_SLO = 465 * MiB, WS_SLW = 104 * MiB, WS_SLD = 465 * MiB;
 constexpr size_t WS_END = 970 * MiB;
 
 __device__ __forceinline__ unsigned f2bf(float f) { unsigned u = __float_as_uint(f); return (u + 0x7fffu + ((u >> 16) & 1u)) >> 16; }
@@ -370,6 +371,54 @@
     bf16* O; int ld;
     __device__ __forceinline__ void operator()(const f32x4 (&acc)[2][2][4][2], const pg8::Unit& u, int wr, int wc, int fr, int fq) const {
         tile_store_bf16<3>(acc, O, ld, u.pm * 256 + wr * 64 + fr, u.pn * 256 + wc * 32 + 8 * fq);
+    }
+};
+
+struct TailOrder {
+    pg8::StaticOrder so; int c, npass, k0a, nta, k0b, ntb;
+    __device__ __forceinline__ void init(int G_, int c_, int npass_, int k0a_, int nta_, int k0b_, int ntb_) { so.init(NPROMPT, 2048, G_, c_, 2048); c = c_; npass = npass_; k0a = k0a_; nta = nta_; k0b = k0b_; ntb = ntb_; }
+    __device__ __forceinline__ bool next(int i, pg8::Unit& u) const {
+        if (i < npass) { so.next(0, u); u.k0 = i ? k0b : k0a; u.nt = i ? ntb : nta; u.kind = i; return true; }
+        const int j = i - npass; if (j >= npass) return false;
+        const int tile = c & 15, sl = c >> 4, nts = (j ? ntb : nta) >> 4;
+        u.pm = 32 + (tile >> 3); u.pn = tile & 7; u.nt = nts; u.k0 = (j ? k0b : k0a) + sl * nts * 64; u.kind = (2 + j) | (sl << 8); return true;
+    }
+    __device__ __forceinline__ void a_ready(const pg8::Unit&) const {}
+    __device__ __forceinline__ void done(const pg8::Unit&) const {}
+};
+struct EpiOutC {
+    static constexpr bool PERM = true, AFTER_DRAIN = false;
+    float* T1; const bf16* SA; const bf16* SB; bf16* MG; float* SL;
+    __device__ __forceinline__ void operator()(const f32x4 (&acc)[2][2][4][2], const pg8::Unit& u, int wr, int wc, int fr, int fq) const {
+        const int kind = u.kind & 255, sl = u.kind >> 8, row0 = u.pm * 256 + wr * 64 + fr, c0 = u.pn * 256 + wc * 32 + 8 * fq;
+        const bf16* GT = (kind & 1) ? SB : SA;
+        float* slab = SL + (size_t)(((kind & 1) * 16 + sl) * 512) * 2048;
+#pragma unroll
+        for (int ai = 0; ai < 2; ++ai)
+#pragma unroll
+            for (int m = 0; m < 4; ++m) {
+                const int row = row0 + ai * 128 + m * 16; const size_t ro = (size_t)row * 2048 + c0;
+#pragma unroll
+                for (int bj = 0; bj < 2; ++bj) {
+                    const u32x4 g = *(const u32x4*)(GT + ro + bj * 128);
+                    const f32x4 v0 = acc[ai][bj][m][0], v1 = acc[ai][bj][m][1];
+                    f32x4 o0 = {v0[0] * bflo(g.x), v0[1] * bfhi(g.x), v0[2] * bflo(g.y), v0[3] * bfhi(g.y)};
+                    f32x4 o1 = {v1[0] * bflo(g.z), v1[1] * bfhi(g.z), v1[2] * bflo(g.w), v1[3] * bfhi(g.w)};
+                    if (kind == 0) { *(f32x4*)(T1 + ro + bj * 128) = o0; *(f32x4*)(T1 + ro + bj * 128 + 4) = o1; }
+                    else if (kind == 1) { const f32x4 t0 = *(const f32x4*)(T1 + ro + bj * 128), t1 = *(const f32x4*)(T1 + ro + bj * 128 + 4);
+                        *(u32x4*)(MG + ro + bj * 128) = (u32x4){pk2(t0[0] + o0[0], t0[1] + o0[1]), pk2(t0[2] + o0[2], t0[3] + o0[3]), pk2(t1[0] + o1[0], t1[1] + o1[1]), pk2(t1[2] + o1[2], t1[3] + o1[3])}; }
+                    else { float* d = slab + (size_t)(row - NPROMPT) * 2048 + c0 + bj * 128; *(f32x4*)d = o0; *(f32x4*)(d + 4) = o1; }
+                }
+            }
+    }
+};
+struct EpiF32S {
+    static constexpr bool PERM = true, AFTER_DRAIN = false;
+    float* O; float* SL;
+    __device__ __forceinline__ void operator()(const f32x4 (&acc)[2][2][4][2], const pg8::Unit& u, int wr, int wc, int fr, int fq) const {
+        const int kind = u.kind & 255, sl = u.kind >> 8, row0 = u.pm * 256 + wr * 64 + fr, c0 = u.pn * 256 + wc * 32 + 8 * fq;
+        if (kind == 0) tile_store_f32(acc, O, 2048, row0, c0);
+        else tile_store_f32(acc, SL + (size_t)(sl * 512) * 2048, 2048, row0 - NPROMPT, c0);
     }
 };
 
@@ -529,68 +578,42 @@
     const int row0 = b * SEQ + c * 64;
     unsigned char* rec0 = ws + WS_GREC + (size_t)((b * 32 + 2 * qh) * 32 + c) * GREC_BYTES;
     for (int r0_ = 0; r0_ < NREP(20); ++r0_) {
-        const int t = tid >> 3, cg = tid & 7;
-#pragma unroll
-        for (int m = 0; m < 2; ++m) {
-            const int ch0 = m * 2048 + qh * 128 + cg * 16;
+        const int cg = tid & 31, rb = tid >> 5, t0 = 4 * rb;
+        const int ch0 = cg < 8 ? qh * 128 + cg * 16 : (cg < 16 ? 2048 + qh * 128 + (cg - 8) * 16 : 4096 + (2 * qh) * 128 + (cg - 16) * 16);
+        f32x4 wt[4][4];
+#pragma unroll
+        for (int j = 0; j < 4; ++j) { const f32x4* wp = (const f32x4*)(cw + (size_t)j * CONVCH + ch0); wt[j][0] = wp[0]; wt[j][1] = wp[1]; wt[j][2] = wp[2]; wt[j][3] = wp[3]; }
+        u32x4 rw[7][2];
+#pragma unroll
+        for (int q = 0; q < 7; ++q) {
+            if (c * 64 + t0 - 3 + q >= 0) { const u32x4* src = (const u32x4*)(UP + (size_t)(row0 + t0 - 3 + q) * CONVCH + ch0); rw[q][0] = src[0]; rw[q][1] = src[1]; }
+            else { rw[q][0] = (u32x4){0u, 0u, 0u, 0u}; rw[q][1] = (u32x4){0u, 0u, 0u, 0u}; }
+        }
+#pragma unroll
+        for (int i = 0; i < 4; ++i) {
             float x[16];
 #pragma unroll
             for (int e = 0; e < 16; ++e) x[e] = 0.f;
 #pragma unroll
             for (int j = 0; j < 4; ++j) {
-                const int tt = c * 64 + t - 3 + j;
-                if (tt >= 0) {
-                    const u32x4* src = (const u32x4*)(UP + (size_t)(row0 + t - 3 + j) * CONVCH + ch0);
-                    const u32x4 w0 = src[0], w1 = src[1];
-                    const f32x4* wp = (const f32x4*)(cw + (size_t)j * CONVCH + ch0);
-                    const f32x4 c0 = wp[0], c1 = wp[1], c2 = wp[2], c3 = wp[3];
-                    x[0] = fmaf(c0[0], bflo(w0.x), x[0]); x[1] = fmaf(c0[1], bfhi(w0.x), x[1]); x[2] = fmaf(c0[2], bflo(w0.y), x[2]); x[3] = fmaf(c0[3], bfhi(w0.y), x[3]);
-                    x[4] = fmaf(c1[0], bflo(w0.z), x[4]); x[5] = fmaf(c1[1], bfhi(w0.z), x[5]); x[6] = fmaf(c1[2], bflo(w0.w), x[6]); x[7] = fmaf(c1[3], bfhi(w0.w), x[7]);
-                    x[8] = fmaf(c2[0], bflo(w1.x), x[8]); x[9] = fmaf(c2[1], bfhi(w1.x), x[9]); x[10] = fmaf(c2[2], bflo(w1.y), x[10]); x[11] = fmaf(c2[3], bfhi(w1.y), x[11]);
-                    x[12] = fmaf(c3[0], bflo(w1.z), x[12]); x[13] = fmaf(c3[1], bfhi(w1.z), x[13]); x[14] = fmaf(c3[2], bflo(w1.w), x[14]); x[15] = fmaf(c3[3], bfhi(w1.w), x[15]);
-                }
+                const u32x4 w0 = rw[i + j][0], w1 = rw[i + j][1];
+                x[0] = fmaf(wt[j][0][0], bflo(w0.x), x[0]); x[1] = fmaf(wt[j][0][1], bfhi(w0.x), x[1]); x[2] = fmaf(wt[j][0][2], bflo(w0.y), x[2]); x[3] = fmaf(wt[j][0][3], bfhi(w0.y), x[3]);
+                x[4] = fmaf(wt[j][1][0], bflo(w0.z), x[4]); x[5] = fmaf(wt[j][1][1], bfhi(w0.z), x[5]); x[6] = fmaf(wt[j][1][2], bflo(w0.w), x[6]); x[7] = fmaf(wt[j][1][3], bfhi(w0.w), x[7]);
+                x[8] = fmaf(wt[j][2][0], bflo(w1.x), x[8]); x[9] = fmaf(wt[j][2][1], bfhi(w1.x), x[9]); x[10] = fmaf(wt[j][2][2], bflo(w1.y), x[10]); x[11] = fmaf(wt[j][2][3], bfhi(w1.y), x[11]);
+                x[12] = fmaf(wt[j][3][0], bflo(w1.z), x[12]); x[13] = fmaf(wt[j][3][1], bfhi(w1.z), x[13]); x[14] = fmaf(wt[j][3][2], bflo(w1.w), x[14]); x[15] = fmaf(wt[j][3][3], bfhi(w1.w), x[15]);
             }
             float ss = 0.f;
 #pragma unroll
             for (int e = 0; e < 16; ++e) { x[e] = siluf_(x[e]); ss = fmaf(x[e], x[e], ss); }
             ss += __shfl_xor(ss, 1); ss += __shfl_xor(ss, 2); ss += __shfl_xor(ss, 4);
-            float r = rsqrtf(ss + EPS); if (m == 0) r *= 0.08838834764831845f;
+            float r = 1.f;
+            if (cg < 16) { r = rsqrtf(ss + EPS); if (cg < 8) r *= 0.08838834764831845f; }
             u32x4 o0, o1;
             o0.x = cvtpk(x[0] * r, x[1] * r); o0.y = cvtpk(x[2] * r, x[3] * r); o0.z = cvtpk(x[4] * r, x[5] * r); o0.w = cvtpk(x[6] * r, x[7] * r);
             o1.x = cvtpk(x[8] * r, x[9] * r); o1.y = cvtpk(x[10] * r, x[11] * r); o1.z = cvtpk(x[12] * r, x[13] * r); o1.w = cvtpk(x[14] * r, x[15] * r);
-            LAS u32x4* dst = (LAS u32x4*)((m ? KS : QS) + t * GP_ST + cg * 16);
+            LAS bf16* img = cg < 8 ? QS + cg * 16 : (cg < 16 ? KS + (cg - 8) * 16 : VS + ((cg - 16) >> 3) * (64 * GP_ST) + ((cg - 16) & 7) * 16);
+            LAS u32x4* dst = (LAS u32x4*)(img + (t0 + i) * GP_ST);
             dst[0] = o0; dst[1] = o1;
-            asm volatile("" ::: "memory");
-        }
-#pragma unroll
-        for (int m = 0; m < 2; ++m) {
-            const int cl = cg * 32 + m * 16;
-            const int ch0 = 4096 + (2 * qh) * 128 + cl;
-            float x[16];
-#pragma unroll
-            for (int e = 0; e < 16; ++e) x[e] = 0.f;
-#pragma unroll
-            for (int j = 0; j < 4; ++j) {
-                const int tt = c * 64 + t - 3 + j;
-                if (tt >= 0) {
-                    const u32x4* src = (const u32x4*)(UP + (size_t)(row0 + t - 3 + j) * CONVCH + ch0);
-                    const u32x4 w0 = src[0], w1 = src[1];
-                    const f32x4* wp = (const f32x4*)(cw + (size_t)j * CONVCH + ch0);
-                    const f32x4 c0 = wp[0], c1 = wp[1], c2 = wp[2], c3 = wp[3];
-                    x[0] = fmaf(c0[0], bflo(w0.x), x[0]); x[1] = fmaf(c0[1], bfhi(w0.x), x[1]); x[2] = fmaf(c0[2], bflo(w0.y), x[2]); x[3] = fmaf(c0[3], bfhi(w0.y), x[3]);
-                    x[4] = fmaf(c1[0], bflo(w0.z), x[4]); x[5] = fmaf(c1[1], bfhi(w0.z), x[5]); x[6] = fmaf(c1[2], bflo(w0.w), x[6]); x[7] = fmaf(c1[3], bfhi(w0.w), x[7]);
-                    x[8] = fmaf(c2[0], bflo(w1.x), x[8]); x[9] = fmaf(c2[1], bfhi(w1.x), x[9]); x[10] = fmaf(c2[2], bflo(w1.y), x[10]); x[11] = fmaf(c2[3], bfhi(w1.y), x[11]);
-                    x[12] = fmaf(c3[0], bflo(w1.z), x[12]); x[13] = fmaf(c3[1], bfhi(w1.z), x[13]); x[14] = fmaf(c3[2], bflo(w1.w), x[14]); x[15] = fmaf(c3[3], bfhi(w1.w), x[15]);
-                }
-            }
-#pragma unroll
-            for (int e = 0; e < 16; ++e) x[e] = siluf_(x[e]);
-            u32x4 o0, o1;
-            o0.x = cvtpk(x[0], x[1]); o0.y = cvtpk(x[2], x[3]); o0.z = cvtpk(x[4], x[5]); o0.w = cvtpk(x[6], x[7]);
-            o1.x = cvtpk(x[8], x[9]); o1.y = cvtpk(x[10], x[11]); o1.z = cvtpk(x[12], x[13]); o1.w = cvtpk(x[14], x[15]);
-            LAS u32x4* dst = (LAS u32x4*)(VS + (cl >> 7) * (64 * GP_ST) + t * GP_ST + (cl & 127));
-            dst[0] = o0; dst[1] = o1;
-            asm volatile("" ::: "memory");
         }
         if (tid < 256) { const int vhh = tid >> 7, k = (tid >> 6) & 1, tt = tid & 63;
             BG[k * 128 + vhh * 64 + tt] = BL[(size_t)(row0 + tt) * 64 + k * 32 + 2 * qh + vhh]; }
@@ -651,20 +674,25 @@
     }
     float X[64];
     for (int r3_ = 0; r3_ < NREP(21); ++r3_) {
-#pragma unroll
-        for (int i = 0; i < 64; ++i) X[i] = 0.f;
         const int vhh = tid >> 8, cc = tid & 255;
-        const LAS float* bet = BG + vhh * 64; const LAS float* eg = BG + 384 + vhh * 64;
-        const LAS bf16* src = (cc < 128) ? (VS + vhh * (64 * GP_ST) + cc) : (KS + (cc - 128));
-        const bool isw = cc >= 128;
-#define GDN_SOLVE_QUARTER(QQ) \
+        {
+            const LAS float* bet = BG + vhh * 64; const LAS float* eg = BG + 384 + vhh * 64;
+            const LAS bf16* src = (cc < 128) ? (VS + vhh * (64 * GP_ST) + cc) : (KS + (cc - 128));
+            const bool isw = cc >= 128;
+#pragma unroll
+            for (int t = 0; t < 64; ++t) { const float bt = bet[t] * (isw ? eg[t] : 1.f); X[t] = bf2f(src[t * GP_ST]) * bt; }
+        }
+        __syncthreads();
+#define GDN_SOLVE_QUARTER(QQ, S4LO) \
         _Pragma("unroll 1") for (int tb = 4 * (QQ); tb < 4 * (QQ) + 4; ++tb) { \
             float rr[4]; \
-            _Pragma("unroll") for (int i = 0; i < 4; ++i) { const int t = 4 * tb + i; const float bt = bet[t] * (isw ? eg[t] : 1.f); rr[i] = bf2f(src[t * GP_ST]) * bt; } \
+            _Pragma("unroll") for (int j = 4 * (QQ); j < 4 * (QQ) + 4; ++j) if (j == tb) { rr[0] = X[4 * j]; rr[1] = X[4 * j + 1]; rr[2] = X[4 * j + 2]; rr[3] = X[4 * j + 3]; } \
             const LAS float* ar = AS + (vhh * 64 + 4 * tb) * GP_AST; \
-            _Pragma("unroll") for (int s4 = 0; s4 < 4 * (QQ) + 4; ++s4) { \
-                const f32x4 a0 = *(const LAS f32x4*)(ar + 4 * s4), a1 = *(const LAS f32x4*)(ar + GP_AST + 4 * s4), a2 = *(const LAS f32x4*)(ar + 2 * GP_AST + 4 * s4), a3 = *(const LAS f32x4*)(ar + 3 * GP_AST + 4 * s4); \
-                _Pragma("unroll") for (int e = 0; e < 4; ++e) { const float x = X[4 * s4 + e]; rr[0] = fmaf(-a0[e], x, rr[0]); rr[1] = fmaf(-a1[e], x, rr[1]); rr[2] = fmaf(-a2[e], x, rr[2]); rr[3] = fmaf(-a3[e], x, rr[3]); } \
+            _Pragma("unroll") for (int s4 = (S4LO); s4 < 4 * (QQ) + 4; ++s4) { \
+                if (s4 < 4 * (QQ) || s4 < tb) { \
+                    const f32x4 a0 = *(const LAS f32x4*)(ar + 4 * s4), a1 = *(const LAS f32x4*)(ar + GP_AST + 4 * s4), a2 = *(const LAS f32x4*)(ar + 2 * GP_AST + 4 * s4), a3 = *(const LAS f32x4*)(ar + 3 * GP_AST + 4 * s4); \
+                    _Pragma("unroll") for (int e = 0; e < 4; ++e) { const float x = X[4 * s4 + e]; rr[0] = fmaf(-a0[e], x, rr[0]); rr[1] = fmaf(-a1[e], x, rr[1]); rr[2] = fmaf(-a2[e], x, rr[2]); rr[3] = fmaf(-a3[e], x, rr[3]); } \
+                } \
                 if ((s4 & 1) == 1) asm volatile("" : "+v"(ar) : "v"(rr[0])); \
             } \
             const f32x4 d1 = *(const LAS f32x4*)(ar + GP_AST + 4 * tb), d2 = *(const LAS f32x4*)(ar + 2 * GP_AST + 4 * tb), d3 = *(const LAS f32x4*)(ar + 3 * GP_AST + 4 * tb); \
@@ -673,14 +701,40 @@
             rr[3] = fmaf(-d3[0], rr[0], rr[3]); rr[3] = fmaf(-d3[1], rr[1], rr[3]); rr[3] = fmaf(-d3[2], rr[2], rr[3]); \
             _Pragma("unroll") for (int j = 4 * (QQ); j < 4 * (QQ) + 4; ++j) if (j == tb) { X[4 * j] = rr[0]; X[4 * j + 1] = rr[1]; X[4 * j + 2] = rr[2]; X[4 * j + 3] = rr[3]; } \
         }
-        GDN_SOLVE_QUARTER(0) GDN_SOLVE_QUARTER(1) GDN_SOLVE_QUARTER(2) GDN_SOLVE_QUARTER(3)
+        GDN_SOLVE_QUARTER(0, 0) GDN_SOLVE_QUARTER(1, 0)
+        const float sg = (cc < 128) ? -1.f : 1.f;
+#pragma unroll
+        for (int t = 0; t < 32; ++t) XL[(vhh * 64 + t) * GP_XST + cc] = (bf16)(cvtpk(X[t] * sg, 0.f) & 0xffffu);
+        __syncthreads();
+        {
+            const int r = lane & 31, h = lane >> 5, ct0 = 2 * (wid & 3);
+            f32x16 Pe, Po;
+#pragma unroll
+            for (int i = 0; i < 16; ++i) { Pe[i] = 0.f; Po[i] = 0.f; }
+#pragma unroll
+            for (int ks = 0; ks < 2; ++ks) {
+                const LAS float* ap = AS + (vhh * 64 + 32 + r) * GP_AST + 16 * ks + 8 * h;
+                const f32x4 a0 = *(const LAS f32x4*)ap, a1 = *(const LAS f32x4*)(ap + 4);
+                const u32x4 au = {cvtpk(a0[0], a0[1]), cvtpk(a0[2], a0[3]), cvtpk(a1[0], a1[1]), cvtpk(a1[2], a1[3])};
+                const LAS bf16* bp = XL + (vhh * 64 + 16 * ks + 8 * h) * GP_XST + 32 * ct0 + r;
+                unsigned be[4], bo[4];
+#pragma unroll
+                for (int j2 = 0; j2 < 4; ++j2) { be[j2] = (unsigned)bp[(2 * j2) * GP_XST] | ((unsigned)bp[(2 * j2 + 1) * GP_XST] << 16); bo[j2] = (unsigned)bp[(2 * j2) * GP_XST + 32] | ((unsigned)bp[(2 * j2 + 1) * GP_XST + 32] << 16); }
+                Pe = MFMA32(__builtin_bit_cast(bf16x8, au), __builtin_bit_cast(bf16x8, ((u32x4){be[0], be[1], be[2], be[3]})), Pe);
+                Po = MFMA32(__builtin_bit_cast(bf16x8, au), __builtin_bit_cast(bf16x8, ((u32x4){bo[0], bo[1], bo[2], bo[3]})), Po);
+            }
+#pragma unroll
+            for (int i = 0; i < 16; ++i) {
+                const float xe = __shfl_xor(Pe[i], 32), xo = __shfl_xor(Po[i], 32);
+                const float pa = h ? xo : Pe[i], pb = h ? Po[i] : xe;
+                const int ra = 32 + (i & 3) + 8 * (i >> 2);
+                X[ra] = fmaf(-sg, pa, X[ra]); X[ra + 4] = fmaf(-sg, pb, X[ra + 4]);
+            }
+        }
+        GDN_SOLVE_QUARTER(2, 8) GDN_SOLVE_QUARTER(3, 8)
 #undef GDN_SOLVE_QUARTER
-    }
-    __syncthreads(); asm volatile("" : "+v"(tid), "+v"(lane));
-    {
-        const int vhh = tid >> 8, cc = tid & 255; const float sg = (cc < 128) ? -1.f : 1.f;
-#pragma unroll
-        for (int t = 0; t < 64; ++t) XL[(vhh * 64 + t) * GP_XST + cc] = (bf16)(cvtpk(X[t] * sg, 0.f) & 0xffffu);
+#pragma unroll
+        for (int t = 32; t < 64; ++t) XL[(vhh * 64 + t) * GP_XST + cc] = (bf16)(cvtpk(X[t] * sg, 0.f) & 0xffffu);
     }
     __syncthreads(); asm volatile("" : "+v"(tid), "+v"(lane));
     for (int r4_ = 0; r4_ < NREP(22); ++r4_) {
@@ -799,10 +853,11 @@
     for (int i = 0; i < NP; ++i) { if (i * (NTHREADS * 16) + (NTHREADS * 16) <= (int)nbytes || off0 + i * (NTHREADS * 16) < nbytes) *(LAS u32x4*)(lds + i * (NTHREADS * 16) + off0) = v[i]; }
     __syncthreads();
 }
-#define LFRAG(off) (*(const LAS bf16x8*)(lds + (off)))
+#define LFRAG(off) (*(const LAS bf16x8*)(lb + (off)))
 __device__ __forceinline__ void gdn_seq_block(const PA& a, LAS unsigned char* lds, int u, int tid, int wid, int lane) {
     unsigned char* ws = a.ws();
     const int b = u >> 5, vh = u & 31, slab = wid;
+    LAS unsigned char* lb = lds;
     bf16* O16 = (bf16*)(ws + WS_O16);
     f32x16 S[4];
 #pragma unroll
@@ -873,6 +928,7 @@
 __device__ __forceinline__ void hgrn_seq_block(const PA& a, LAS unsigned char* lds, int u, int tid, int wid, int lane) {
     unsigned char* ws = a.ws();
     const int b = u >> 4, hd = u & 15, slab = wid;
+    LAS unsigned char* lb = lds;
     bf16* O16 = (bf16*)(ws + WS_O16);
     f32x16 S[4];
 #pragma unroll
@@ -880,8 +936,7 @@
 #pragma unroll
         for (int i = 0; i < 16; ++i) S[d][i] = 0.f;
     for (int c = 0; c < 32; ++c) {
-        const unsigned char* rec = ws + WS_HREC + (size_t)((b * 16 + hd) * 32 + c) * HREC_BYTES;
-        stage_image<8>(lds, rec, HR_IMG, tid);
+        stage_image<8>(lds, ws + WS_HREC + (size_t)((b * 16 + hd) * 32 + c) * HREC_BYTES, HR_IMG, tid);
         asm volatile("" : "+v"(lane));
         const int r = lane & 31, h = lane >> 5;
         if (wid < 4) {
@@ -911,7 +966,7 @@
 #pragma unroll
                     for (int i = 0; i < 16; ++i) op[(size_t)(32 * rt + crow_(i, h)) * 6144] = (bf16)(cvtpk(o[rt][i], 0.f) & 0xffffu);
             }
-            const LAS float* dec = (const LAS float*)(lds + HR_DEC);
+            const LAS float* dec = (const LAS float*)(lb + HR_DEC);
 #pragma unroll
             for (int d = 0; d < 4; ++d) {
 #pragma unroll
@@ -1051,7 +1106,7 @@
     SEAM(1);
     if (IN(2)) for (int rep_ = 0; rep_ < NREP(2); ++rep_) { if (rep_) { const PA ab = PA::get(); xcd_barrier((unsigned*)ab.ws() + CW_BAR, xcc, bst, wid * 64 + lane_id_(), (unsigned)G); }
         const PA a = PA::get(); unsigned char* ws = a.ws(); const int lane = lane_id_(), tid = wid * 64 + lane; (void)tid;
-        pg8::Gemm g{(const bf16*)(ws + WS_A1), (const bf16*)(ws + WS_BTIN), 2048, 2048, 2048}; pg8::StaticOrder S; S.init(MROWS, N_INP, G, bx);
+        pg8::Gemm g{(const bf16*)(ws + WS_A1), (const bf16*)(ws + WS_BTIN), 2048, 2048, 2048}; pg8::StaticOrder S; S.init(MROWS, N_INP, G, bx, 2048);
         EpiIn E{ws, a.in(I_LB), a.in(I_ALOG), a.in(I_DTB)};
         pg8::gemm_phase<EpiIn, pg8::StaticOrder, true, true>(lds, g, S, E, wid);
     }
@@ -1120,9 +1175,10 @@
             else { const int r = (itv) - NI_GS; hgrn_item(a, wl, r >> 6, (r >> 2) & 15, r & 3, ln, SS); } } while (0)
         {
             volatile LAS int* tk = (volatile LAS int*)(lds + LDS_ST_OFF + 16);
+            for (int ri_ = 0; ri_ < NREP(24); ++ri_)
             for (;;) {
                 __syncthreads();
-                if (wid == 0 && lane_id_() == 0) tk[0] = (int)atomicAdd(ctr, 16u);
+                if (wid == 0 && lane_id_() == 0) tk[0] = (int)atomicAdd(ctr + 2 * ri_, 16u);
                 __syncthreads();
                 const int base = __builtin_amdgcn_readfirstlane(tk[0]);
                 if (base >= NI_HS + NI_GS) break;
@@ -1168,24 +1224,28 @@
     }
     SEAM(5);
     if (IN(6)) for (int rep_ = 0; rep_ < NREP(6); ++rep_) { if (rep_) { const PA ab = PA::get(); xcd_barrier((unsigned*)ab.ws() + CW_BAR, xcc, bst, wid * 64 + lane_id_(), (unsigned)G); }
-        const PA a = PA::get(); unsigned char* ws = a.ws(); const int lane = lane_id_(), tid = wid * 64 + lane; (void)tid;
-        pg8::Gemm g{(const bf16*)(ws + WS_OA), (const bf16*)(ws + WS_BTOUT), 6144, 6144, 2048}; pg8::StaticOrder S; S.init(MROWS, 2048, G, bx);
-        EpiOut1 E{(float*)(ws + WS_T1), (const bf16*)(ws + WS_SA)};
-        pg8::gemm_phase<EpiOut1, pg8::StaticOrder, true, true>(lds, g, S, E, wid);
+        const PA a = PA::get(); unsigned char* ws = a.ws();
+        pg8::Gemm g{(const bf16*)(ws + WS_OA), (const bf16*)(ws + WS_BTOUT), 6144, 6144, 6144}; TailOrder S; S.init(G, bx, 2, 0, 32, 2048, 64);
+        EpiOutC E{(float*)(ws + WS_T1), (const bf16*)(ws + WS_SA), (const bf16*)(ws + WS_SB), (bf16*)(ws + WS_MG), (float*)(ws + WS_SLO)};
+        pg8::gemm_phase<EpiOutC, TailOrder, true, true>(lds, g, S, E, wid);
     }
     SEAM(6);
     if (IN(7)) for (int rep_ = 0; rep_ < NREP(7); ++rep_) { if (rep_) { const PA ab = PA::get(); xcd_barrier((unsigned*)ab.ws() + CW_BAR, xcc, bst, wid * 64 + lane_id_(), (unsigned)G); }
-        const PA a = PA::get(); unsigned char* ws = a.ws(); const int lane = lane_id_(), tid = wid * 64 + lane; (void)tid;
-        pg8::Gemm g{(const bf16*)(ws + WS_OA) + 2048, (const bf16*)(ws + WS_BTOUT) + 2048, 6144, 6144, 4096}; pg8::StaticOrder S; S.init(MROWS, 2048, G, bx);
-        EpiOut2 E{(const float*)(ws + WS_T1), (const bf16*)(ws + WS_SB), (bf16*)(ws + WS_MG)};
-        pg8::gemm_phase<EpiOut2, pg8::StaticOrder, true, true>(lds, g, S, E, wid);
+        const PA a = PA::get(); unsigned char* ws = a.ws(); const int lane = lane_id_(), tid = wid * 64 + lane;
+        const float* SL = (const float*)(ws + WS_SLO); bf16* MG = (bf16*)(ws + WS_MG) + (size_t)NPROMPT * 2048;
+        for (int i = vcu * NTHREADS + tid; i < 512 * 2048 / 8; i += G * NTHREADS) {
+            f32x4 s0 = {0.f, 0.f, 0.f, 0.f}, s1 = {0.f, 0.f, 0.f, 0.f};
+#pragma unroll 8
+            for (int k = 0; k < 32; ++k) { const f32x4* p = (const f32x4*)(SL + (size_t)k * 512 * 2048 + (size_t)i * 8); s0 += p[0]; s1 += p[1]; }
+            *(u32x4*)(MG + (size_t)i * 8) = (u32x4){pk2(s0[0], s0[1]), pk2(s0[2], s0[3]), pk2(s1[0], s1[1]), pk2(s1[2], s1[3])};
+        }
     }
     SEAM(7);
     if (IN(8)) for (int rep_ = 0; rep_ < NREP(8); ++rep_) { if (rep_) { const PA ab = PA::get(); xcd_barrier((unsigned*)ab.ws() + CW_BAR, xcc, bst, wid * 64 + lane_id_(), (unsigned)G); }
-        const PA a = PA::get(); unsigned char* ws = a.ws(); const int lane = lane_id_(), tid = wid * 64 + lane; (void)tid;
-        pg8::Gemm g{(const bf16*)(ws + WS_MG), (const bf16*)(ws + WS_BTO), 2048, 2048, 2048}; pg8::StaticOrder S; S.init(MROWS, 2048, G, bx);
-        EpiF32 E{(float*)(ws + WS_MIX), 2048};
-        pg8::gemm_phase<EpiF32, pg8::StaticOrder, true, true>(lds, g, S, E, wid);
+        const PA a = PA::get(); unsigned char* ws = a.ws();
+        pg8::Gemm g{(const bf16*)(ws + WS_MG), (const bf16*)(ws + WS_BTO), 2048, 2048, 2048}; TailOrder S; S.init(G, bx, 1, 0, 32, 0, 0);
+        EpiF32S E{(float*)(ws + WS_MIX), (float*)(ws + WS_SLW)};
+        pg8::gemm_phase<EpiF32S, TailOrder, true, true>(lds, g, S, E, wid);
     }
     SEAM(8);
     if (IN(9)) for (int rep_ = 0; rep_ < NREP(9); ++rep_) { if (rep_) { const PA ab = PA::get(); xcd_barrier((unsigned*)ab.ws() + CW_BAR, xcc, bst, wid * 64 + lane_id_(), (unsigned)G); }
@@ -1195,7 +1255,12 @@
             const f32x4* xr = (const f32x4*)xrow_ptr(a, row) + lane; const f32x4* mr = (const f32x4*)(MIX + (size_t)row * DM) + lane; const float* md = mod + (size_t)seq_of_row(row) * NADA;
             f32x4 v[8]; float ss = 0.f;
 #pragma unroll
-            for (int j = 0; j < 8; ++j) { v[j] = mr[64 * j]; ss += (v[j][0] * v[j][0] + v[j][1] * v[j][1]) + (v[j][2] * v[j][2] + v[j][3] * v[j][3]); }
+            for (int j = 0; j < 8; ++j) {
+                if (row < NPROMPT) v[j] = mr[64 * j];
+                else { const f32x4* sp = (const f32x4*)(ws + WS_SLW) + (size_t)(row - NPROMPT) * 512 + lane + 64 * j; f32x4 t = sp[0];
+#pragma unroll
+                    for (int k = 1; k < 16; ++k) t += sp[(size_t)k * 512 * 512]; v[j] = t; }
+                ss += (v[j][0] * v[j][0] + v[j][1] * v[j][1]) + (v[j][2] * v[j][2] + v[j][3] * v[j][3]); }
             const float r1 = rsqrtf(wave_sum(ss) * (1.f / DM) + EPS);
             f32x4* ho = (f32x4*)(H + (size_t)row * DM) + lane; float s2 = 0.f;
 #pragma unroll
@@ -1213,16 +1278,16 @@
     SEAM(9);
     if (IN(10)) for (int rep_ = 0; rep_ < NREP(10); ++rep_) { if (rep_) { const PA ab = PA::get(); xcd_barrier((unsigned*)ab.ws() + CW_BAR, xcc, bst, wid * 64 + lane_id_(), (unsigned)G); }
         const PA a = PA::get(); unsigned char* ws = a.ws(); const int lane = lane_id_(), tid = wid * 64 + lane; (void)tid;
-        pg8::Gemm g{(const bf16*)(ws + WS_A1), (const bf16*)(ws + WS_BTUP), 2048, 2048, 2048}; pg8::StaticOrder S; S.init(MROWS, DFF, G, bx);
+        pg8::Gemm g{(const bf16*)(ws + WS_A1), (const bf16*)(ws + WS_BTUP), 2048, 2048, 2048}; pg8::StaticOrder S; S.init(MROWS, DFF, G, bx, 2048);
         EpiRelu2 E{(bf16*)(ws + WS_U2), DFF};
         pg8::gemm_phase<EpiRelu2, pg8::StaticOrder, true, true>(lds, g, S, E, wid);
     }
     SEAM(10);
     if (IN(11)) for (int rep_ = 0; rep_ < NREP(11); ++rep_) { if (rep_) { const PA ab = PA::get(); xcd_barrier((unsigned*)ab.ws() + CW_BAR, xcc, bst, wid * 64 + lane_id_(), (unsigned)G); }
         const PA a = PA::get(); unsigned char* ws = a.ws(); const int lane = lane_id_(), tid = wid * 64 + lane; (void)tid;
-        pg8::Gemm g{(const bf16*)(ws + WS_U2), (const bf16*)(ws + WS_BTDN), DFF, DFF, DFF}; pg8::StaticOrder S; S.init(MROWS, 2048, G, bx);
-        EpiF32 E{(float*)(ws + WS_FF), 2048};
-        pg8::gemm_phase<EpiF32, pg8::StaticOrder, true, true>(lds, g, S, E, wid);
+        pg8::Gemm g{(const bf16*)(ws + WS_U2), (const bf16*)(ws + WS_BTDN), DFF, DFF, DFF}; TailOrder S; S.init(G, bx, 1, 0, 128, 0, 0);
+        EpiF32S E{(float*)(ws + WS_FF), (float*)(ws + WS_SLD)};
+        pg8::gemm_phase<EpiF32S, TailOrder, true, true>(lds, g, S, E, wid);
     }
     SEAM(11);
     if (IN(12)) for (int rep_ = 0; rep_ < NREP(12); ++rep_) { if (rep_) { const PA ab = PA::get(); xcd_barrier((unsigned*)ab.ws() + CW_BAR, xcc, bst, wid * 64 + lane_id_(), (unsigned)G); }
@@ -1232,7 +1297,12 @@
             const f32x4* fr_ = (const f32x4*)(FF + (size_t)row * DM) + lane; const f32x4* hr = (const f32x4*)(H + (size_t)row * DM) + lane; const float* md = mod + (size_t)seq_of_row(row) * NADA;
             f32x4 v[8]; float ss = 0.f;
 #pragma unroll
-            for (int j = 0; j < 8; ++j) { v[j] = fr_[64 * j]; ss += (v[j][0] * v[j][0] + v[j][1] * v[j][1]) + (v[j][2] * v[j][2] + v[j][3] * v[j][3]); }
+            for (int j = 0; j < 8; ++j) {
+                if (row < NPROMPT) v[j] = fr_[64 * j];
+                else { const f32x4* sp = (const f32x4*)(ws + WS_SLD) + (size_t)(row - NPROMPT) * 512 + lane + 64 * j; f32x4 t = sp[0];
+#pragma unroll
+                    for (int k = 1; k < 16; ++k) t += sp[(size_t)k * 512 * 512]; v[j] = t; }
+                ss += (v[j][0] * v[j][0] + v[j][1] * v[j][1]) + (v[j][2] * v[j][2] + v[j][3] * v[j][3]); }
             const float r = rsqrtf(wave_sum(ss) * (1.f / DM) + EPS);
             f32x4* yo = (f32x4*)(a.out() + O_Y + (size_t)row * DM) + lane;
 #pragma unroll
```

Result: faster. 2.667 ms (-8.2%).
